# Kernel optimization log

Measured on AMD Instinct MI355X. Metric: run time of the kernel, lower is better.

## Reference

```python
"""Hybrid decoder trunk with parallel head groups (Hymba-style integration).

Each of DEPTH layers:
  h = RMSNorm(x)
  p = h @ W_in  (one combined input projection; columns split among all head groups)
    short-conv group (4 heads x 64):    y_A = B * causal_dwconv3(C * h_A)
    chunked spatial-gating group (4x64): y_B = u * (tril(W_s) v_chunk + b), chunks of 128
    stick-breaking attention (8 x 64):  y_C = sum_{s<t} beta_ts prod_{s<j<t}(1-beta_tj) v_s
  per-group RMSNorm, concat over head groups -> @ W_out, residual add
  h2 = RMSNorm(x); gated MLP with causal depthwise width-3 conv between up-projection
  and activation; residual add
Final RMSNorm.

Inputs:  x (BATCH, SEQ, D_MODEL) float32 plus per-layer stacked parameters.
Output:  (BATCH, SEQ, D_MODEL).
"""
import math
import jax, jax.numpy as jnp
from jax import lax
import numpy as np

D_MODEL = 1024
BATCH = 1
SEQ = 16384
DEPTH = 4

HEAD_DIM = 64
CONV_HEADS = 4
CONV_WIDTH = CONV_HEADS * HEAD_DIM
SGU_HEADS = 4
SGU_WIDTH = SGU_HEADS * HEAD_DIM
SB_HEADS = 8
SB_WIDTH = SB_HEADS * HEAD_DIM
D_MIX = CONV_WIDTH + SGU_WIDTH + SB_WIDTH
CHUNK = 128
SB_BLOCK = 128
CONV_K = 3
D_FF = 2816
EPS = 1e-6
IN_SIZES = (CONV_WIDTH, CONV_WIDTH, CONV_WIDTH,
            SGU_WIDTH, SGU_WIDTH,
            SB_WIDTH, SB_WIDTH, SB_WIDTH)
IN_COLS = sum(IN_SIZES)
IN_SPLITS = tuple(int(s) for s in np.cumsum(IN_SIZES)[:-1])
OUT_SPLITS = (CONV_WIDTH, CONV_WIDTH + SGU_WIDTH)


def rmsnorm(x, g):
    xf = x.astype(jnp.float32)
    y = xf * lax.rsqrt(jnp.mean(xf * xf, axis=-1, keepdims=True) + EPS)
    return (y * g.astype(jnp.float32)).astype(x.dtype)


def causal_dwconv(x, w):
    S = x.shape[1]
    xp = jnp.pad(x, ((0, 0), (CONV_K - 1, 0), (0, 0)))
    y = w[0] * xp[:, 0:S]
    for i in range(1, CONV_K):
        y = y + w[i] * xp[:, i:i + S]
    return y


def spatial_gating(u, v, g_norm, w_s, b_s):
    Bsz, S, _ = v.shape
    v = rmsnorm(v, g_norm)
    vc = v.reshape(Bsz, S // CHUNK, CHUNK, SGU_HEADS, HEAD_DIM)
    mask = jnp.tril(jnp.ones((CHUNK, CHUNK), dtype=w_s.dtype))
    mixed = jnp.einsum('hts,bcshd->bcthd', w_s * mask, vc)
    mixed = mixed + b_s.T[None, None, :, :, None]
    return u * mixed.reshape(Bsz, S, SGU_WIDTH)


def stick_breaking_attention(q, k, v):
    Bsz, S, H, Dh = q.shape
    f32 = jnp.float32
    q = (q.astype(f32) * (1.0 / math.sqrt(Dh))).transpose(0, 2, 1, 3)
    k = k.astype(f32).transpose(0, 2, 1, 3)
    v = v.astype(f32).transpose(0, 2, 1, 3)
    n_blocks = S // SB_BLOCK
    t_idx = jnp.arange(SB_BLOCK)[:, None]
    s_idx = jnp.arange(SB_BLOCK)[None, :]

    def query_block(i):
        q_blk = lax.dynamic_slice_in_dim(q, i * SB_BLOCK, SB_BLOCK, axis=2)

        def key_step(n, carry):
            acc, log_surv = carry
            j = i - n
            k_blk = lax.dynamic_slice_in_dim(k, j * SB_BLOCK, SB_BLOCK, axis=2)
            v_blk = lax.dynamic_slice_in_dim(v, j * SB_BLOCK, SB_BLOCK, axis=2)
            z = jnp.einsum('bhtd,bhsd->bhts', q_blk, k_blk)
            valid = (j < i) | (s_idx < t_idx)
            log_1mb = jnp.where(valid, jax.nn.log_sigmoid(-z), 0.0)
            suffix = lax.cumsum(log_1mb, axis=3, reverse=True) - log_1mb
            log_w = jax.nn.log_sigmoid(z) + suffix + log_surv[..., None]
            w = jnp.where(valid, jnp.exp(log_w), 0.0)
            acc = acc + jnp.einsum('bhts,bhsd->bhtd', w, v_blk)
            return acc, log_surv + jnp.sum(log_1mb, axis=-1)

        init = (jnp.zeros((Bsz, H, SB_BLOCK, Dh), f32),
                jnp.zeros((Bsz, H, SB_BLOCK), f32))
        acc, _ = lax.fori_loop(0, i + 1, key_step, init)
        return acc

    out = lax.map(query_block, jnp.arange(n_blocks))
    return out.transpose(1, 0, 3, 2, 4).reshape(Bsz, S, H * Dh)


def setup_inputs(seed: int = 0) -> dict:
    key = jax.random.key(seed)
    ks = jax.random.split(key, 16)
    n = jax.random.normal
    f32 = jnp.float32
    return {
        "x": n(ks[0], (BATCH, SEQ, D_MODEL), f32),
        "norm_mix": 1.0 + 0.05 * n(ks[1], (DEPTH, D_MODEL), f32),
        "w_in": n(ks[2], (DEPTH, D_MODEL, IN_COLS), f32) * D_MODEL ** -0.5,
        "conv_w": n(ks[3], (DEPTH, CONV_K, CONV_WIDTH), f32) * CONV_K ** -0.5,
        "sgu_norm": 1.0 + 0.05 * n(ks[4], (DEPTH, SGU_WIDTH), f32),
        "sgu_w": n(ks[5], (DEPTH, SGU_HEADS, CHUNK, CHUNK), f32) * CHUNK ** -0.5,
        "sgu_b": 1.0 + 0.1 * n(ks[6], (DEPTH, SGU_HEADS, CHUNK), f32),
        "out_norm": 1.0 + 0.05 * n(ks[7], (DEPTH, D_MIX), f32),
        "w_out": n(ks[8], (DEPTH, D_MIX, D_MODEL), f32) * D_MIX ** -0.5,
        "norm_ffn": 1.0 + 0.05 * n(ks[9], (DEPTH, D_MODEL), f32),
        "w_up": n(ks[10], (DEPTH, D_MODEL, 2 * D_FF), f32) * D_MODEL ** -0.5,
        "ffn_conv": n(ks[11], (DEPTH, CONV_K, 2 * D_FF), f32) * CONV_K ** -0.5,
        "w_down": n(ks[12], (DEPTH, D_FF, D_MODEL), f32) * D_FF ** -0.5,
        "norm_final": 1.0 + 0.05 * n(ks[13], (D_MODEL,), f32),
    }


def reference(x, norm_mix, w_in, conv_w, sgu_norm, sgu_w, sgu_b, out_norm, w_out,
              norm_ffn, w_up, ffn_conv, w_down, norm_final):
    Bsz, S, _ = x.shape
    for l in range(DEPTH):
        h = rmsnorm(x, norm_mix[l])
        p = h @ w_in[l]
        gb, gc, hc, u, vs, q, k, v = jnp.split(p, IN_SPLITS, axis=-1)
        y_conv = gb * causal_dwconv(gc * hc, conv_w[l])
        y_sgu = spatial_gating(u, vs, sgu_norm[l], sgu_w[l], sgu_b[l])
        y_sb = stick_breaking_attention(
            q.reshape(Bsz, S, SB_HEADS, HEAD_DIM),
            k.reshape(Bsz, S, SB_HEADS, HEAD_DIM),
            v.reshape(Bsz, S, SB_HEADS, HEAD_DIM)).astype(x.dtype)
        g_a, g_b, g_c = jnp.split(out_norm[l], OUT_SPLITS)
        y = jnp.concatenate([rmsnorm(y_conv, g_a), rmsnorm(y_sgu, g_b),
                             rmsnorm(y_sb, g_c)], axis=-1)
        x = x + y @ w_out[l]
        h2 = rmsnorm(x, norm_ffn[l])
        gu = causal_dwconv(h2 @ w_up[l], ffn_conv[l])
        g, up = jnp.split(gu, 2, axis=-1)
        x = x + (jax.nn.silu(g) * up) @ w_down[l]
    return rmsnorm(x, norm_final)
```

## Files before the change

kernel.hip:

```cpp
#include <hip/hip_runtime.h>
#include <hip/hip_cooperative_groups.h>
#include <cstdio>
#include <cstdint>
namespace cg = cooperative_groups;
namespace pg8 {
#define PG8_LAS __attribute__((address_space(3)))
typedef unsigned short bf16_t;
typedef short bf16x8 __attribute__((ext_vector_type(8)));
typedef float f32x4 __attribute__((ext_vector_type(4)));
typedef unsigned u32x4 __attribute__((ext_vector_type(4)));
typedef unsigned u32x2 __attribute__((ext_vector_type(2)));
constexpr int BM = 256, BK = 64, HALF = 128, HTB = HALF * BK * 2  , STAGE_BYTES = 8 * HTB, NXCD = 8, WGM = 8;

__host__ __device__ __forceinline__ int lds_byte(int r, int c) { const int st = (r >> 4) * 2 + (c >> 5), rr = r & 15, cc = c & 31, ob = rr * 64 + cc * 2; return st * 1024 + (ob ^ (((ob >> 9) & 1) << 5)); }
__host__ __device__ __forceinline__ void stage_rc(int b, int& R, int& C) { const int st = b / 1024, sb = b % 1024, swz = sb ^ (((sb >> 9) & 1) << 5); R = (st >> 1) * 16 + swz / 64; C = (st & 1) * 32 + (swz % 64) / 2; }
__host__ __device__ __forceinline__ int perm32(int rho) { const int n = rho >> 4, i = rho & 15; return 8 * (i >> 2) + 4 * n + (i & 3); }

struct Unit { int pm, pn; };
struct Gemm { const bf16_t* A; const bf16_t* Bt; int M, N, K; int arows; };

struct StaticOrder {
    int nM, nN, nwg, G, c;
    __host__ __device__ void init(int M, int N, int G_, int c_) { nM = M / BM; nN = N / BM; nwg = nM * nN; G = G_; c = c_; }
    __host__ __device__ bool next(int i, Unit& u) const {
        const long L = (long)i * G + c; if (L >= nwg) return false;
        int wgid = (int)L; { const int q = nwg / NXCD, r = nwg % NXCD, xcd = wgid % NXCD, off = wgid / NXCD; wgid = (xcd < r ? xcd * (q + 1) : r * (q + 1) + (xcd - r) * q) + off; }
        const int nig = WGM * nN, gid = wgid / nig, fm = gid * WGM, gsz = (nM - fm) < WGM ? (nM - fm) : WGM;
        u.pm = fm + ((wgid % nig) % gsz); u.pn = (wgid % nig) / gsz; return true;
    }
    __device__ __forceinline__ void a_ready(const Unit&) const {}
    __device__ __forceinline__ void done(const Unit&) const {}
};

__device__ __forceinline__ unsigned cvt_pk_bf16(float lo, float hi) { unsigned r; asm volatile("v_cvt_pk_bf16_f32 %0, %1, %2" : "=v"(r) : "v"(lo), "v"(hi)); return r; }
struct EpiScaleBf16 {
    static constexpr bool PERM = true, AFTER_DRAIN = false, PERMA = false;
    bf16_t* O; int ldc; const float* part; PG8_LAS float* rsl;
    __device__ __forceinline__ void operator()(const f32x4 (&acc)[2][2][4][2], const Unit& u, int wr, int wc, int fr, int fq) const {
        { const int t = (wr * 4 + wc) * 64 + fq * 16 + fr;
          if (t < 256) { const __attribute__((address_space(1))) f32x4* pp = (const __attribute__((address_space(1))) f32x4*)(part + (size_t)(u.pm * BM + t) * 16); const f32x4 a = pp[0], b = pp[1], c = pp[2], d = pp[3];
              const f32x4 s4 = (a + b) + (c + d); const float ss = (s4[0] + s4[1]) + (s4[2] + s4[3]); rsl[t] = __builtin_amdgcn_rsqf(ss * (1.0f / 1024.0f) + 1e-6f); } }
        asm volatile("s_waitcnt lgkmcnt(0)" ::: "memory"); __builtin_amdgcn_s_barrier(); asm volatile("" ::: "memory");
        const int row0 = u.pm * BM + wr * 64 + fr; const int col0 = u.pn * BM + wc * 32 + 8 * fq;
#pragma unroll
        for (int ai = 0; ai < 2; ++ai)
#pragma unroll
            for (int m = 0; m < 4; ++m) { const int row = row0 + ai * HALF + m * 16;
                const float rs = rsl[ai * HALF + wr * 64 + m * 16 + fr];
                bf16_t* rowp = O + (size_t)row * ldc + col0;
#pragma unroll
                for (int bj = 0; bj < 2; ++bj) { const f32x4 v0 = acc[ai][bj][m][0] * rs, v1 = acc[ai][bj][m][1] * rs;
                    u32x4 w; w.x = cvt_pk_bf16(v0[0], v0[1]); w.y = cvt_pk_bf16(v0[2], v0[3]); w.z = cvt_pk_bf16(v1[0], v1[1]); w.w = cvt_pk_bf16(v1[2], v1[3]);
                    *(__attribute__((address_space(1))) u32x4*)(rowp + bj * HALF) = w; } }
    }
};
struct EpiResid {
    static constexpr bool PERM = true, AFTER_DRAIN = false, PERMA = false;
    bf16_t* xb; float* part;
    __device__ __forceinline__ void operator()(const f32x4 (&acc)[2][2][4][2], const Unit& u, int wr, int wc, int fr, int fq) const {
        const int row0 = u.pm * BM + wr * 64 + fr; const int col0 = u.pn * BM + wc * 32 + 8 * fq;
        u32x4 pre[3][2];
#define PG8_RLOAD(g_) do { const size_t o_ = (size_t)(row0 + ((g_) >> 2) * HALF + ((g_) & 3) * 16) * 1024 + col0; \
            pre[(g_) % 3][0] = *(const __attribute__((address_space(1))) u32x4*)(xb + o_); pre[(g_) % 3][1] = *(const __attribute__((address_space(1))) u32x4*)(xb + o_ + HALF); } while (0)
        PG8_RLOAD(0); PG8_RLOAD(1);
#pragma unroll
        for (int g = 0; g < 8; ++g) { const int ai = g >> 2, m = g & 3;
            if (g + 2 < 8) PG8_RLOAD(g + 2);
            asm volatile("" ::: "memory");
            const int row = row0 + ai * HALF + m * 16; const size_t off = (size_t)row * 1024 + col0; float ss = 0.f;
#pragma unroll
            for (int bj = 0; bj < 2; ++bj) { const u32x4 b = pre[g % 3][bj];
                const f32x4 b0 = {__uint_as_float(b.x << 16), __uint_as_float(b.x & 0xffff0000u), __uint_as_float(b.y << 16), __uint_as_float(b.y & 0xffff0000u)};
                const f32x4 b1 = {__uint_as_float(b.z << 16), __uint_as_float(b.z & 0xffff0000u), __uint_as_float(b.w << 16), __uint_as_float(b.w & 0xffff0000u)};
                const f32x4 v0 = acc[ai][bj][m][0] + b0, v1 = acc[ai][bj][m][1] + b1;
                ss += (v0[0] * v0[0] + v0[1] * v0[1]) + (v0[2] * v0[2] + v0[3] * v0[3]) + (v1[0] * v1[0] + v1[1] * v1[1]) + (v1[2] * v1[2] + v1[3] * v1[3]);
                u32x4 w; w.x = cvt_pk_bf16(v0[0], v0[1]); w.y = cvt_pk_bf16(v0[2], v0[3]); w.z = cvt_pk_bf16(v1[0], v1[1]); w.w = cvt_pk_bf16(v1[2], v1[3]);
                *(__attribute__((address_space(1))) u32x4*)(xb + off + bj * HALF) = w; }
            ss += __shfl_xor(ss, 16); ss += __shfl_xor(ss, 32);
            if (fq == 0) ((__attribute__((address_space(1))) float*)part)[(size_t)row * 16 + u.pn * 4 + wc] = ss;
            asm volatile("" ::: "memory"); }
#undef PG8_RLOAD
    }
};
#define PG8_DPP(oldv, srcv, ctrl) __builtin_bit_cast(float, __builtin_amdgcn_update_dpp(__builtin_bit_cast(int, (float)(oldv)), __builtin_bit_cast(int, (float)(srcv)), (ctrl), 0xf, 0xf, false))
struct EpiGate {
    static constexpr bool PERM = true, AFTER_DRAIN = false, PERMA = true;
    bf16_t* Aout; const float* part; const float* fconv; PG8_LAS float* xch;
    __device__ __forceinline__ void operator()(f32x4 (&acc)[2][2][4][2], const Unit& u, int wr, int wc, int fr, int fq) const {
        PG8_LAS float* rsl = xch + 2048;
        { const int t = (wr * 4 + wc) * 64 + fq * 16 + fr;
          if (t < 256) { const int row = u.pm * 254 - 2 + t; const bool ok = row >= 0 && row < 16384; const int rc = ok ? row : 0;
              const __attribute__((address_space(1))) f32x4* pp = (const __attribute__((address_space(1))) f32x4*)(part + (size_t)rc * 16); const f32x4 a = pp[0], b = pp[1], c = pp[2], d = pp[3];
              const f32x4 s4 = (a + b) + (c + d); const float ss = (s4[0] + s4[1]) + (s4[2] + s4[3]);
              rsl[t] = ok ? __builtin_amdgcn_rsqf(ss * (1.0f / 1024.0f) + 1e-6f) : 0.f; } }
        asm volatile("s_waitcnt lgkmcnt(0)" ::: "memory"); __builtin_amdgcn_s_barrier(); asm volatile("" ::: "memory");
        const int ccol = wc * 32 + 8 * fq;
#pragma unroll
        for (int ai = 0; ai < 2; ++ai) { const f32x4 rs4 = *(const PG8_LAS f32x4*)(rsl + ai * HALF + wr * 64 + 4 * fr);
#pragma unroll
            for (int m = 0; m < 4; ++m)
#pragma unroll
                for (int bj = 0; bj < 2; ++bj) { acc[ai][bj][m][0] *= rs4[m]; acc[ai][bj][m][1] *= rs4[m]; } }
        if (fr == 15) {
#pragma unroll
            for (int ai = 0; ai < 2; ++ai)
#pragma unroll
                for (int bj = 0; bj < 2; ++bj)
#pragma unroll
                    for (int n = 0; n < 2; ++n) { *(PG8_LAS f32x4*)(xch + ((2 * ai + wr) * 2 + 0) * 256 + bj * HALF + ccol + 4 * n) = acc[ai][bj][2][n]; *(PG8_LAS f32x4*)(xch + ((2 * ai + wr) * 2 + 1) * 256 + bj * HALF + ccol + 4 * n) = acc[ai][bj][3][n]; }
        }
        asm volatile("s_waitcnt lgkmcnt(0)" ::: "memory"); __builtin_amdgcn_s_barrier(); asm volatile("" ::: "memory");
        const int ch0 = u.pn * HALF + ccol;
#pragma unroll
        for (int ai = 0; ai < 2; ++ai) {
            const int grp = 2 * ai + wr;
            u32x2 keep[4];
#pragma unroll
            for (int n = 0; n < 2; ++n) {
                asm volatile("" ::: "memory");
                const float* fw = fconv + ch0 + 4 * n;
                const f32x4 wg0 = *(const __attribute__((address_space(1))) f32x4*)(fw), wg1 = *(const __attribute__((address_space(1))) f32x4*)(fw + 5632), wg2 = *(const __attribute__((address_space(1))) f32x4*)(fw + 2 * 5632);
                const f32x4 wu0 = *(const __attribute__((address_space(1))) f32x4*)(fw + 2816), wu1 = *(const __attribute__((address_space(1))) f32x4*)(fw + 5632 + 2816), wu2 = *(const __attribute__((address_space(1))) f32x4*)(fw + 2 * 5632 + 2816);
                f32x4 g62 = {0.f, 0.f, 0.f, 0.f}, g63 = g62, u62 = g62, u63 = g62;
                if (grp > 0) { const PG8_LAS float* xb_ = xch + ((grp - 1) * 2) * 256 + ccol + 4 * n;
                    g62 = *(const PG8_LAS f32x4*)(xb_); g63 = *(const PG8_LAS f32x4*)(xb_ + 256); u62 = *(const PG8_LAS f32x4*)(xb_ + HALF); u63 = *(const PG8_LAS f32x4*)(xb_ + 256 + HALF); }
                float o[4][4];
#pragma unroll
                for (int j = 0; j < 4; ++j) {
                    const float g0 = acc[ai][0][0][n][j], g1 = acc[ai][0][1][n][j], g2 = acc[ai][0][2][n][j], g3 = acc[ai][0][3][n][j];
                    const float u0 = acc[ai][1][0][n][j], u1 = acc[ai][1][1][n][j], u2 = acc[ai][1][2][n][j], u3 = acc[ai][1][3][n][j];
                    const float gm1 = PG8_DPP(g63[j], g3, 0x111), gm2 = PG8_DPP(g62[j], g2, 0x111);
                    const float um1 = PG8_DPP(u63[j], u3, 0x111), um2 = PG8_DPP(u62[j], u2, 0x111);
                    const float G0 = wg0[j] * gm2 + wg1[j] * gm1 + wg2[j] * g0, G1 = wg0[j] * gm1 + wg1[j] * g0 + wg2[j] * g1, G2 = wg0[j] * g0 + wg1[j] * g1 + wg2[j] * g2, G3 = wg0[j] * g1 + wg1[j] * g2 + wg2[j] * g3;
                    const float U0 = wu0[j] * um2 + wu1[j] * um1 + wu2[j] * u0, U1 = wu0[j] * um1 + wu1[j] * u0 + wu2[j] * u1, U2 = wu0[j] * u0 + wu1[j] * u1 + wu2[j] * u2, U3 = wu0[j] * u1 + wu1[j] * u2 + wu2[j] * u3;
                    o[0][j] = G0 * __builtin_amdgcn_rcpf(1.0f + __expf(-G0)) * U0; o[1][j] = G1 * __builtin_amdgcn_rcpf(1.0f + __expf(-G1)) * U1;
                    o[2][j] = G2 * __builtin_amdgcn_rcpf(1.0f + __expf(-G2)) * U2; o[3][j] = G3 * __builtin_amdgcn_rcpf(1.0f + __expf(-G3)) * U3; }
#pragma unroll
                for (int m = 0; m < 4; ++m) { const int r = ai * HALF + wr * 64 + 4 * fr + m, row = u.pm * 254 - 2 + r;
                    u32x2 w; w.x = cvt_pk_bf16(o[m][0], o[m][1]); w.y = cvt_pk_bf16(o[m][2], o[m][3]);
                    if (n == 0) keep[m] = w;
                    else if (r >= 2 && row < 16384) { u32x4 w4; w4.x = keep[m].x; w4.y = keep[m].y; w4.z = w.x; w4.w = w.y; *(__attribute__((address_space(1))) u32x4*)(Aout + (size_t)row * 2816 + ch0) = w4; } }
            }
        }
    }
};
template <class Epi, class Sched, bool ALIGN_EPI = false, bool SP2 = false>
__device__ __forceinline__ void gemm_phase(PG8_LAS unsigned char* lds, const Gemm g, const Sched& S, const Epi& E) {
    int tid = threadIdx.x; asm volatile("" : "+v"(tid));
    const int wid = __builtin_amdgcn_readfirstlane(tid >> 6), lane = tid & 63, wr = wid >> 2, wc = wid & 3, fr = lane & 15, fq = lane >> 4;
    const int K = g.K, nt = K / BK;
    unsigned voffA[2], voffB[2];
#pragma unroll
    for (int i = 0; i < 2; ++i) { int R, C; stage_rc(tid * 16 + i * 8192, R, C); const int Rb = Epi::PERM ? ((R & ~31) + perm32(R & 31)) : R;
        const int Ra = Epi::PERMA ? ((R & ~63) + 4 * (R & 15) + ((R >> 4) & 3)) : R;
        voffA[i] = (unsigned)(Ra * K + C) * 2u; voffB[i] = (unsigned)(Rb * K + C) * 2u; }
    const size_t kstep = (size_t)(BK * 2);
    const size_t hstep = (size_t)HALF * K * 2;
    const size_t tstep = 2 * hstep;
    const size_t tstepA = (size_t)g.arows * K * 2;
    const unsigned ldsw = (unsigned)wid * 1024u;
    const int aoff = lds_byte(wr * 64 + fr, fq * 8), boff = lds_byte(wc * 32 + fr, fq * 8);
#define PG8_SA(b, h) (((b) * 2 + (h)) * HTB)
#define PG8_SB(b, h) ((4 + (b) * 2 + (h)) * HTB)
#define PG8_STAGE(bufoff, gbase, voff) do { _Pragma("unroll") for (int _i = 0; _i < 2; ++_i) \
        __builtin_amdgcn_global_load_lds((const unsigned*)((const char*)(gbase) + (voff)[_i]), (PG8_LAS unsigned*)(lds + (bufoff) + ldsw + _i * 8192), 16, 0, 0); } while (0)
#define PG8_LDA(dst, b, h) do { _Pragma("unroll") for (int m = 0; m < 4; ++m) _Pragma("unroll") for (int k = 0; k < 2; ++k) dst[m][k] = *(const PG8_LAS bf16x8*)(lds + PG8_SA(b, h) + aoff + m * 2048 + k * 1024); } while (0)
#define PG8_LDB(dst, b, h) do { _Pragma("unroll") for (int n = 0; n < 2; ++n) _Pragma("unroll") for (int k = 0; k < 2; ++k) dst[n][k] = *(const PG8_LAS bf16x8*)(lds + PG8_SB(b, h) + boff + n * 2048 + k * 1024); } while (0)
#define PG8_MMA(ai, bj, At, Bt) do { __builtin_amdgcn_s_setprio(1); _Pragma("unroll") for (int m = 0; m < 4; ++m) _Pragma("unroll") for (int n = 0; n < 2; ++n) _Pragma("unroll") for (int k = 0; k < 2; ++k) \
        acc[ai][bj][m][n] = __builtin_amdgcn_mfma_f32_16x16x32_bf16(Bt[n][k], At[m][k], acc[ai][bj][m][n], 0, 0, 0); __builtin_amdgcn_s_setprio(0); } while (0)
#define PG8_WAIT_V(n) asm volatile("s_waitcnt vmcnt(" #n ")" ::: "memory")
#define PG8_WAIT_L(n) asm volatile("s_waitcnt lgkmcnt(" #n ")" ::: "memory")
#define PG8_BAR __builtin_amdgcn_s_barrier()
#define PG8_SCHED __builtin_amdgcn_sched_barrier(0)
    Unit cur, nxt; int ui = 0;
    if (!S.next(0, cur)) return;
    f32x4 acc[2][2][4][2];
#pragma unroll
    for (int a = 0; a < 2; ++a)
#pragma unroll
        for (int b = 0; b < 2; ++b)
#pragma unroll
            for (int m = 0; m < 4; ++m)
#pragma unroll
                for (int n = 0; n < 2; ++n) acc[a][b][m][n] = (f32x4){0.f, 0.f, 0.f, 0.f};
    bf16x8 At[4][2], B0[2][2], B1[2][2];
    const char* cA = (const char*)g.A + (size_t)cur.pm * tstepA; const char* cB = (const char*)g.Bt + (size_t)cur.pn * tstep;
    S.a_ready(cur);
    if constexpr (SP2) {
        PG8_STAGE(PG8_SB(0, 0), cB, voffB); PG8_STAGE(PG8_SB(0, 1), cB + hstep, voffB); PG8_STAGE(PG8_SA(0, 0), cA, voffA); PG8_STAGE(PG8_SA(0, 1), cA + hstep, voffA);
        if (wr == 1) PG8_BAR;
        PG8_WAIT_V(2); PG8_BAR;
        PG8_STAGE(PG8_SB(1, 0), cB + kstep, voffB); PG8_STAGE(PG8_SA(1, 0), cA + kstep, voffA); PG8_STAGE(PG8_SB(1, 1), cB + hstep + kstep, voffB);
        PG8_WAIT_V(6); PG8_BAR;
    } else {
        PG8_STAGE(PG8_SB(0, 0), cB, voffB); PG8_STAGE(PG8_SA(0, 0), cA, voffA); PG8_STAGE(PG8_SB(0, 1), cB + hstep, voffB); PG8_STAGE(PG8_SA(0, 1), cA + hstep, voffA);
        if (wr == 1) PG8_BAR;
        PG8_WAIT_V(4); PG8_BAR;
        PG8_STAGE(PG8_SB(1, 0), cB + kstep, voffB); PG8_STAGE(PG8_SA(1, 0), cA + kstep, voffA); PG8_STAGE(PG8_SB(1, 1), cB + hstep + kstep, voffB);
        PG8_WAIT_V(6); PG8_BAR;
    }
    for (;;) {
        const bool has_next = S.next(ui + 1, nxt);
        const char* nA = has_next ? (const char*)g.A + (size_t)nxt.pm * tstepA : cA; const char* nB = has_next ? (const char*)g.Bt + (size_t)nxt.pn * tstep : cB;
        for (int t = 0; t < nt; t += 2) {
            const bool last = (t == nt - 2);
            const char* a1 = cA + (size_t)(t + 1) * kstep;
            const char* a2 = last ? nA : cA + (size_t)(t + 2) * kstep; const char* b2 = last ? nB : cB + (size_t)(t + 2) * kstep;
            const char* a3 = a2 + kstep; const char* b3 = b2 + kstep;
            if (last && has_next) S.a_ready(nxt);
            if constexpr (SP2) {
            PG8_LDB(B0, 0, 0); PG8_LDB(B1, 0, 1); PG8_SCHED; PG8_LDA(At, 0, 0); PG8_STAGE(PG8_SA(1, 1), a1 + hstep, voffA);
            PG8_WAIT_V(8); PG8_WAIT_L(0); PG8_BAR; PG8_MMA(0, 0, At, B0); PG8_MMA(0, 1, At, B1); PG8_BAR; PG8_SCHED;
            PG8_LDA(At, 0, 1); PG8_STAGE(PG8_SB(0, 0), b2, voffB); PG8_STAGE(PG8_SB(0, 1), b2 + hstep, voffB); PG8_STAGE(PG8_SA(0, 0), a2, voffA);
            PG8_WAIT_V(8); PG8_WAIT_L(0); PG8_BAR; PG8_MMA(1, 0, At, B0); PG8_MMA(1, 1, At, B1); PG8_BAR; PG8_SCHED;
            PG8_LDB(B0, 1, 0); PG8_LDB(B1, 1, 1); PG8_SCHED; PG8_LDA(At, 1, 0); PG8_STAGE(PG8_SA(0, 1), a2 + hstep, voffA);
            PG8_WAIT_V(8); PG8_WAIT_L(0); PG8_BAR; PG8_MMA(0, 0, At, B0); PG8_MMA(0, 1, At, B1); PG8_BAR; PG8_SCHED;
            PG8_LDA(At, 1, 1); PG8_STAGE(PG8_SB(1, 0), b3, voffB); PG8_STAGE(PG8_SB(1, 1), b3 + hstep, voffB); PG8_STAGE(PG8_SA(1, 0), a3, voffA);
            PG8_WAIT_V(8); PG8_WAIT_L(0); PG8_BAR; PG8_MMA(1, 0, At, B0); PG8_MMA(1, 1, At, B1); PG8_BAR; PG8_SCHED;
            } else {
            PG8_LDB(B0, 0, 0); PG8_SCHED; PG8_LDA(At, 0, 0); PG8_STAGE(PG8_SA(1, 1), a1 + hstep, voffA);
            PG8_WAIT_L(8); PG8_BAR; PG8_WAIT_L(0); PG8_MMA(0, 0, At, B0); PG8_BAR; PG8_SCHED;
            PG8_LDB(B1, 0, 1); PG8_STAGE(PG8_SB(0, 0), b2, voffB);
            PG8_BAR; PG8_WAIT_L(0); PG8_MMA(0, 1, At, B1); PG8_BAR;
            PG8_LDA(At, 0, 1); PG8_STAGE(PG8_SA(0, 0), a2, voffA);
            PG8_BAR; PG8_WAIT_L(0); PG8_MMA(1, 0, At, B0); PG8_BAR; PG8_SCHED;
            PG8_STAGE(PG8_SB(0, 1), b2 + hstep, voffB);
            PG8_WAIT_V(6); PG8_BAR; PG8_MMA(1, 1, At, B1); PG8_BAR;
            PG8_LDB(B0, 1, 0); PG8_SCHED; PG8_LDA(At, 1, 0); PG8_STAGE(PG8_SA(0, 1), a2 + hstep, voffA);
            PG8_WAIT_L(8); PG8_BAR; PG8_WAIT_L(0); PG8_MMA(0, 0, At, B0); PG8_BAR; PG8_SCHED;
            PG8_LDB(B1, 1, 1); PG8_STAGE(PG8_SB(1, 0), b3, voffB);
            PG8_BAR; PG8_WAIT_L(0); PG8_MMA(0, 1, At, B1); PG8_BAR;
            PG8_LDA(At, 1, 1); PG8_STAGE(PG8_SA(1, 0), a3, voffA);
            PG8_BAR; PG8_WAIT_L(0); PG8_MMA(1, 0, At, B0); PG8_BAR; PG8_SCHED;
            PG8_STAGE(PG8_SB(1, 1), b3 + hstep, voffB);
            PG8_WAIT_V(6); PG8_BAR; PG8_MMA(1, 1, At, B1); PG8_BAR;
            }
        }
        if constexpr (ALIGN_EPI) { if (wr == 0) PG8_BAR; }
        if constexpr (!Epi::AFTER_DRAIN) { E(acc, cur, wr, wc, fr, fq); S.done(cur); }
        if (!has_next) break;
#pragma unroll
        for (int a = 0; a < 2; ++a)
#pragma unroll
            for (int b = 0; b < 2; ++b)
#pragma unroll
                for (int m = 0; m < 4; ++m)
#pragma unroll
                    for (int n = 0; n < 2; ++n) acc[a][b][m][n] = (f32x4){0.f, 0.f, 0.f, 0.f};
        cur = nxt; cA = nA; cB = nB; ++ui;
        if constexpr (ALIGN_EPI) { if (wr == 1) PG8_BAR; }
    }
    PG8_WAIT_V(0);
    if constexpr (!ALIGN_EPI) { if (wr == 0) PG8_BAR; }
    PG8_BAR;
    if constexpr (Epi::AFTER_DRAIN) { E.fused(acc, cur, wr, wc, fr, fq, lds, wid, lane); S.done(cur); }
#undef PG8_SA
#undef PG8_SB
#undef PG8_STAGE
#undef PG8_LDA
#undef PG8_LDB
#undef PG8_MMA
#undef PG8_WAIT_V
#undef PG8_WAIT_L
#undef PG8_BAR
#undef PG8_SCHED
}
}
constexpr int S = 16384, DM = 1024, DEPTH = 4, NIN = 2816, DFF = 2816, NUP = 5632;
constexpr float EPS = 1e-6f;
constexpr int NWAVES = 8, NTHR = 512;
constexpr size_t MiB = 1u << 20;
constexpr size_t WS_WIN = 1 * MiB, WS_WOUT = 23 * MiB, WS_WUP = 31 * MiB, WS_WDN = 75 * MiB;
constexpr size_t WS_PART = 97 * MiB;
constexpr size_t WS_XB = 98 * MiB + 4096;
constexpr size_t WS_P = 131 * MiB;
constexpr size_t WS_Y = 219 * MiB;
constexpr size_t WS_GU = 131 * MiB;
constexpr size_t WS_A = 219 * MiB;
constexpr size_t WS_END = 307 * MiB;
constexpr int LDS_BYTES = 147456;
#define LAS __attribute__((address_space(3)))
typedef unsigned short bf16;
typedef unsigned v4u __attribute__((ext_vector_type(4)));
typedef unsigned v2u __attribute__((ext_vector_type(2)));
typedef float f32x4 __attribute__((ext_vector_type(4)));
typedef float f32x16 __attribute__((ext_vector_type(16)));
typedef short bf16x8 __attribute__((ext_vector_type(8)));
#define LDS_WAIT() asm volatile("s_waitcnt lgkmcnt(0)" ::: "memory")
__device__ __forceinline__ unsigned pk2(float lo, float hi) { return pg8::cvt_pk_bf16(lo, hi); }
__device__ __forceinline__ float bflo(unsigned u) { return __uint_as_float(u << 16); }
__device__ __forceinline__ float bfhi(unsigned u) { return __uint_as_float(u & 0xffff0000u); }
__device__ __forceinline__ float bf1(bf16 v) { return __uint_as_float((unsigned)v << 16); }
#define WS_DPP(v, ctrl) __builtin_bit_cast(float, __builtin_amdgcn_update_dpp(0, __builtin_bit_cast(int, (float)(v)), (ctrl), 0xf, 0xf, true))
__device__ __forceinline__ float wave_sum(float v) {
    v += WS_DPP(v, 0xB1); v += WS_DPP(v, 0x4E); v += WS_DPP(v, 0x141); v += WS_DPP(v, 0x140);
    const int iv = __builtin_bit_cast(int, v);
    const float a = __builtin_bit_cast(float, __builtin_amdgcn_readlane(iv, 0)), b = __builtin_bit_cast(float, __builtin_amdgcn_readlane(iv, 16));
    const float c = __builtin_bit_cast(float, __builtin_amdgcn_readlane(iv, 32)), d = __builtin_bit_cast(float, __builtin_amdgcn_readlane(iv, 48));
    return (a + b) + (c + d);
}

__device__ __forceinline__ void cvt_item(const float* W, int K, int N, bf16* WT, const float* gain, int mode, LAS float* scr, int item, int lane) {
    const int nblk = N / 32, kb = item / nblk, nb = item % nblk, k0 = 64 * kb, n0 = 32 * nb;
    float wv[32];
#pragma unroll
    for (int i = 0; i < 32; ++i) { const int kk = 2 * i + (lane >> 5); wv[i] = ((const __attribute__((address_space(1))) float*)W)[(size_t)(k0 + kk) * N + n0 + (lane & 31)]; }
#pragma unroll
    for (int i = 0; i < 32; ++i) { const int kk = 2 * i + (lane >> 5); const float g = gain ? ((const __attribute__((address_space(1))) float*)gain)[k0 + kk] : 1.0f; scr[kk * 33 + (lane & 31)] = wv[i] * g; }
    LDS_WAIT(); asm volatile("" ::: "memory");
    const float cs = (mode == 1 && n0 >= 1280 && n0 < 1792) ? 0.125f * 1.4426950408889634f : 1.0f;
    int rb = n0;
    if (mode == 2) { rb = (n0 < DFF) ? 256 * (n0 / 128) + (n0 % 128) : 256 * ((n0 - DFF) / 128) + 128 + ((n0 - DFF) % 128); }
    const int c = lane & 7;
#pragma unroll
    for (int j = 0; j < 4; ++j) { const int n = (lane >> 3) + 8 * j; const LAS float* s = scr + (8 * c) * 33 + n;
        v4u o; o.x = pk2(s[0 * 33] * cs, s[1 * 33] * cs); o.y = pk2(s[2 * 33] * cs, s[3 * 33] * cs); o.z = pk2(s[4 * 33] * cs, s[5 * 33] * cs); o.w = pk2(s[6 * 33] * cs, s[7 * 33] * cs);
        *(__attribute__((address_space(1))) v4u*)(WT + (size_t)(rb + n) * K + k0 + 8 * c) = o; }
    LDS_WAIT(); asm volatile("" ::: "memory");
}

typedef __attribute__((address_space(1))) unsigned gu32;
#define XB_TMO      128
#define XB_XCNT(j)  (256  + 64 * (j))
#define XB_XSUB(j)  (1280 + 64 * (j))
#define XB_XGEN(j)  (2304 + 64 * (j))
#define XB_TOP      3328
#define XB_TOPGEN   3392
#define XCD_BAR_WORDS 3456
#define XB_SPIN_CAP (1u << 18)

__device__ __forceinline__ unsigned xb_ld(unsigned* p)              { return __hip_atomic_load(p, __ATOMIC_RELAXED, __HIP_MEMORY_SCOPE_AGENT); }
__device__ __forceinline__ unsigned xb_add(unsigned* p, unsigned v) { return __hip_atomic_fetch_add(p, v, __ATOMIC_RELAXED, __HIP_MEMORY_SCOPE_AGENT); }
__device__ __forceinline__ unsigned xb_xcc_id() { return (unsigned)__builtin_amdgcn_s_getreg((3 << 11) | 20) & 0xFu; }
#define XB_SPIN(cond, bar) do { unsigned _sp = 0; while (cond) { __builtin_amdgcn_s_sleep(1); \
    if ((++_sp & 255u) == 0u) { if (xb_ld(&(bar)[XB_TMO])) break; if (_sp > XB_SPIN_CAP) { atomicAdd(&(bar)[XB_TMO], 1u); break; } } } } while (0)

struct XcdBarrier {
    unsigned* bar; unsigned x;
    volatile LAS unsigned* st;
};

__device__ __forceinline__ XcdBarrier xcd_barrier_post(unsigned* bar, volatile LAS unsigned* st) {
    XcdBarrier b; b.bar = bar; b.x = xb_xcc_id(); b.st = st;
    if (threadIdx.x == 0) (void)xb_add(&bar[XB_XCNT(b.x)], 1u);
    return b;
}
__device__ __forceinline__ void xcd_barrier_complete(unsigned* bar, unsigned x, unsigned& nloc, unsigned& nx) {
    const unsigned G = gridDim.x * gridDim.y * gridDim.z;
    unsigned sum, cnt, mine, sp = 0u;
    for (;;) {
        sum = 0u; cnt = 0u; mine = 0u;
#pragma unroll
        for (unsigned j = 0; j < 16; ++j) { const unsigned c = xb_ld(&bar[XB_XCNT(j)]); sum += c; cnt += (c > 0u) ? 1u : 0u; mine = (j == x) ? c : mine; }
        if (sum == G) break;
        __builtin_amdgcn_s_sleep(1);
        if ((++sp & 255u) == 0u) { if (xb_ld(&bar[XB_TMO])) break; if (sp > XB_SPIN_CAP) { atomicAdd(&bar[XB_TMO], 1u); break; } }
    }
    nloc = mine > 0u ? mine : 1u; nx = cnt > 0u ? cnt : 1u;
}

__device__ __forceinline__ void xcd_barrier(const XcdBarrier& b) {
    asm volatile("s_waitcnt vmcnt(0)" ::: "memory");
    __syncthreads();
    if (threadIdx.x == 0) {
        unsigned* bar = b.bar;
        __builtin_amdgcn_s_waitcnt(0);
        unsigned nloc = b.st[0], nx = b.st[1];
        if (nloc == 0u) { xcd_barrier_complete(bar, b.x, nloc, nx); b.st[0] = nloc; b.st[1] = nx; }
        const unsigned old = xb_add(&bar[XB_XSUB(b.x)], 1u);
        const unsigned gen = old / nloc;
        if (old + 1u == (gen + 1u) * nloc) {
            __builtin_amdgcn_fence(__ATOMIC_RELEASE, "agent");
            asm volatile("s_waitcnt vmcnt(0)" ::: "memory");
            const unsigned og = xb_add(&bar[XB_TOP], 1u);
            const unsigned tg = og / nx;
            if (og + 1u == (tg + 1u) * nx) xb_add(&bar[XB_TOPGEN], 1u);
            else XB_SPIN(xb_ld(&bar[XB_TOPGEN]) == tg, bar);
            __builtin_amdgcn_fence(__ATOMIC_ACQUIRE, "agent");
            xb_add(&bar[XB_XGEN(b.x)], 1u);
            asm volatile("s_waitcnt vmcnt(0)" ::: "memory");
        } else {
            XB_SPIN(xb_ld(&bar[XB_XGEN(b.x)]) == gen, bar);
            __builtin_amdgcn_fence(__ATOMIC_ACQUIRE, "agent");
            asm volatile("s_waitcnt vmcnt(0)" ::: "memory");
        }
    }
    __syncthreads();
}

struct CvtSrc { const float *w_in, *w_out, *w_up, *w_down, *norm_mix, *out_norm, *norm_ffn; bf16 *Win_t, *Wout_t, *Wup_t, *Wdn_t; };
__device__ __forceinline__ void cvt_layer_item(const CvtSrc& c, int l, int r, LAS float* scr, int lane) {
    const float* W; bf16* WT; const float* gain; int K, N, mode;
    if (r < 1408) { W = c.w_in + (size_t)l * DM * NIN; K = DM; N = NIN; WT = c.Win_t + (size_t)l * NIN * DM; gain = c.norm_mix + l * DM; mode = 1; }
    else if (r < 1920) { r -= 1408; W = c.w_out + (size_t)l * DM * DM; K = DM; N = DM; WT = c.Wout_t + (size_t)l * DM * DM; gain = c.out_norm + l * DM; mode = 0; }
    else if (r < 4736) { r -= 1920; W = c.w_up + (size_t)l * DM * NUP; K = DM; N = NUP; WT = c.Wup_t + (size_t)l * NUP * DM; gain = c.norm_ffn + l * DM; mode = 2; }
    else { r -= 4736; W = c.w_down + (size_t)l * DFF * DM; K = DFF; N = DM; WT = c.Wdn_t + (size_t)l * DM * DFF; gain = nullptr; mode = 0; }
    cvt_item(W, K, N, WT, gain, mode, scr, r, lane);
}
__device__ __forceinline__ const float* ldptr(const volatile LAS unsigned* PT, int k) {
    const unsigned lo = __builtin_amdgcn_readfirstlane(PT[2 * k]), hi = __builtin_amdgcn_readfirstlane(PT[2 * k + 1]);
    return (const float*)(const __attribute__((address_space(1))) float*)(((unsigned long long)hi << 32) | lo);
}
struct Args { const float* in[14]; float* out; unsigned char* ws; };

__device__ __forceinline__ void norm_store_rows(const LAS float* tile, bf16* Y, int t0, int coff, int wave, int lane) {
#pragma unroll 2
    for (int i = 0; i < 8; ++i) { const int r = wave * 8 + i; const f32x4 v = *(const LAS f32x4*)(tile + r * 260 + lane * 4);
        const float ss = wave_sum((v[0] * v[0] + v[1] * v[1]) + (v[2] * v[2] + v[3] * v[3]));
        const float rs = __builtin_amdgcn_rsqf(ss * (1.0f / 256.0f) + EPS);
        v2u o; o.x = pk2(v[0] * rs, v[1] * rs); o.y = pk2(v[2] * rs, v[3] * rs);
        *(__attribute__((address_space(1))) v2u*)(Y + (size_t)(t0 + r) * DM + coff + lane * 4) = o; }
}

__device__ __forceinline__ void mixer_unit(LAS unsigned char* lds, int unit, const bf16* P, bf16* Y, const float* conv_w, const float* sgu_norm, const float* sgu_w, const float* sgu_b, int tid, int wave, int lane) {
    const int t0 = unit * 64;
    asm volatile("" : "+v"(tid), "+v"(lane));
    LAS bf16* vnT = (LAS bf16*)lds;
    LAS float* tile = (LAS float*)(lds + 69632);
    LAS float* sm_ss = (LAS float*)(lds + 69632 + 66560);
    {
        const int hd = wave, r = lane & 31, h = lane >> 5;
        const int pr = (r & 0x13) | ((r & 4) << 1) | ((r & 8) >> 1);
        LAS bf16* Vt = (LAS bf16*)(lds + wave * 5120);
        bf16x8 atri[2];
#pragma unroll
        for (int sI = 0; sI < 2; ++sI) { v4u t;
            t.x = ((16 * sI + 8 * h + 0 > pr) ? 0x3F80u : 0u) | ((16 * sI + 8 * h + 1 > pr) ? 0x3F800000u : 0u); t.y = ((16 * sI + 8 * h + 2 > pr) ? 0x3F80u : 0u) | ((16 * sI + 8 * h + 3 > pr) ? 0x3F800000u : 0u);
            t.z = ((16 * sI + 8 * h + 4 > pr) ? 0x3F80u : 0u) | ((16 * sI + 8 * h + 5 > pr) ? 0x3F800000u : 0u); t.w = ((16 * sI + 8 * h + 6 > pr) ? 0x3F80u : 0u) | ((16 * sI + 8 * h + 7 > pr) ? 0x3F800000u : 0u);
            atri[sI] = __builtin_bit_cast(bf16x8, t); }
        f32x16 oacc[2][2];
        bf16x8 kfn[4]; v4u vvn[4];
        { const bf16* kp = P + (size_t)(t0 + 32 + pr) * NIN + 1792 + hd * 64 + 8 * h;
#pragma unroll
          for (int ks = 0; ks < 4; ++ks) kfn[ks] = *(const __attribute__((address_space(1))) bf16x8*)(kp + 16 * ks);
#pragma unroll
          for (int i = 0; i < 4; ++i) vvn[i] = *(const __attribute__((address_space(1))) v4u*)(P + (size_t)(t0 + 32 + (lane >> 3) + 8 * i) * NIN + 2304 + hd * 64 + 8 * (lane & 7)); }
        LAS bf16x8* Qs = (LAS bf16x8*)(lds + 40960 + wave * 8192);
#pragma unroll
        for (int ks = 0; ks < 4; ++ks) { Qs[ks * 64 + lane] = *(const __attribute__((address_space(1))) bf16x8*)(P + (size_t)(t0 + r) * NIN + 1280 + hd * 64 + 16 * ks + 8 * h); Qs[(4 + ks) * 64 + lane] = *(const __attribute__((address_space(1))) bf16x8*)(P + (size_t)(t0 + 32 + r) * NIN + 1280 + hd * 64 + 16 * ks + 8 * h); }
#pragma unroll
        for (int a = 0; a < 2; ++a)
#pragma unroll
            for (int b = 0; b < 2; ++b) oacc[a][b] = (f32x16){};
        float lsA = 0.f, lsB = 0.f; bool actA = true, actB = true;
#define SB_CHAIN(Z, O0, O1, LS, DIAGV) do { \
            f32x16 cin; float Lv[16]; \
            _Pragma("unroll") for (int jj = 0; jj < 16; ++jj) { const float zz = Z[jj]; const float ex = __builtin_amdgcn_exp2f(-fabsf(zz)); const float lsig = fminf(zz, 0.f) - __builtin_amdgcn_logf(1.0f + ex); \
                Lv[jj] = lsig - zz; cin[jj] = lsig + LS; } \
            if (DIAGV) { _Pragma("unroll") for (int jj = 0; jj < 16; ++jj) { const int keyl = 16 * (jj >> 3) + 8 * h + (jj & 7); Lv[jj] = (keyl < r) ? Lv[jj] : 0.f; } } \
            float rowsum = 0.f; unsigned lh[8], ll[8]; \
            _Pragma("unroll") for (int j = 0; j < 16; j += 2) { rowsum += Lv[j] + Lv[j + 1]; \
                const unsigned hp = pk2(Lv[j], Lv[j + 1]); lh[j >> 1] = hp; ll[j >> 1] = pk2(Lv[j] - bflo(hp), Lv[j + 1] - bfhi(hp)); } \
            const bf16x8 bh0 = __builtin_bit_cast(bf16x8, (v4u){lh[0], lh[1], lh[2], lh[3]}), bh1 = __builtin_bit_cast(bf16x8, (v4u){lh[4], lh[5], lh[6], lh[7]}); \
            const bf16x8 bl0 = __builtin_bit_cast(bf16x8, (v4u){ll[0], ll[1], ll[2], ll[3]}), bl1 = __builtin_bit_cast(bf16x8, (v4u){ll[4], ll[5], ll[6], ll[7]}); \
            f32x16 lw = __builtin_amdgcn_mfma_f32_32x32x16_bf16(atri[0], bh0, cin, 0, 0, 0); \
            lw = __builtin_amdgcn_mfma_f32_32x32x16_bf16(atri[1], bh1, lw, 0, 0, 0); \
            lw = __builtin_amdgcn_mfma_f32_32x32x16_bf16(atri[0], bl0, lw, 0, 0, 0); \
            lw = __builtin_amdgcn_mfma_f32_32x32x16_bf16(atri[1], bl1, lw, 0, 0, 0); \
            float wv[16]; \
            _Pragma("unroll") for (int jj = 0; jj < 16; ++jj) wv[jj] = __builtin_amdgcn_exp2f(lw[jj]); \
            if (DIAGV) { _Pragma("unroll") for (int jj = 0; jj < 16; ++jj) { const int keyl = 16 * (jj >> 3) + 8 * h + (jj & 7); wv[jj] = (keyl < r) ? wv[jj] : 0.f; } } \
            unsigned wp[8]; \
            _Pragma("unroll") for (int j = 0; j < 16; j += 2) wp[j >> 1] = pk2(wv[j], wv[j + 1]); \
            const bf16x8 w0 = __builtin_bit_cast(bf16x8, (v4u){wp[0], wp[1], wp[2], wp[3]}), w1 = __builtin_bit_cast(bf16x8, (v4u){wp[4], wp[5], wp[6], wp[7]}); \
            const LAS bf16* vr = Vt + r * 40 + 8 * h; \
            O0 = __builtin_amdgcn_mfma_f32_32x32x16_bf16(*(const LAS bf16x8*)(vr), w0, O0, 0, 0, 0); \
            O0 = __builtin_amdgcn_mfma_f32_32x32x16_bf16(*(const LAS bf16x8*)(vr + 16), w1, O0, 0, 0, 0); \
            O1 = __builtin_amdgcn_mfma_f32_32x32x16_bf16(*(const LAS bf16x8*)(vr + 32 * 40), w0, O1, 0, 0, 0); \
            O1 = __builtin_amdgcn_mfma_f32_32x32x16_bf16(*(const LAS bf16x8*)(vr + 32 * 40 + 16), w1, O1, 0, 0, 0); \
            LS += rowsum + __shfl_xor(rowsum, 32); } while (0)
        for (int k0 = t0 + 32;; k0 -= 32) {
            const bool doA = actA && (k0 <= t0);
            f32x16 zB = {}, zA = {};
            if (actB) {
#pragma unroll
                for (int ks = 0; ks < 4; ++ks) zB = __builtin_amdgcn_mfma_f32_32x32x16_bf16(kfn[ks], Qs[(4 + ks) * 64 + lane], zB, 0, 0, 0); }
            if (doA) {
#pragma unroll
                for (int ks = 0; ks < 4; ++ks) zA = __builtin_amdgcn_mfma_f32_32x32x16_bf16(kfn[ks], Qs[ks * 64 + lane], zA, 0, 0, 0); }
#pragma unroll
            for (int i = 0; i < 4; ++i) { const int key = (lane >> 3) + 8 * i, c = lane & 7; const v4u vv = vvn[i];
                LAS bf16* vd = Vt + (8 * c) * 40 + key;
                vd[0] = (bf16)(vv.x & 0xffffu); vd[40] = (bf16)(vv.x >> 16); vd[80] = (bf16)(vv.y & 0xffffu); vd[120] = (bf16)(vv.y >> 16);
                vd[160] = (bf16)(vv.z & 0xffffu); vd[200] = (bf16)(vv.z >> 16); vd[240] = (bf16)(vv.w & 0xffffu); vd[280] = (bf16)(vv.w >> 16); }
            if (k0 >= 32) { const bf16* kp = P + (size_t)(k0 - 32 + pr) * NIN + 1792 + hd * 64 + 8 * h;
#pragma unroll
                for (int ks = 0; ks < 4; ++ks) kfn[ks] = *(const __attribute__((address_space(1))) bf16x8*)(kp + 16 * ks);
#pragma unroll
                for (int i = 0; i < 4; ++i) vvn[i] = *(const __attribute__((address_space(1))) v4u*)(P + (size_t)(k0 - 32 + (lane >> 3) + 8 * i) * NIN + 2304 + hd * 64 + 8 * (lane & 7)); }
            if (actB) { const bool dg = (k0 == t0 + 32); SB_CHAIN(zB, oacc[1][0], oacc[1][1], lsB, dg);
                if (__builtin_amdgcn_ballot_w64(lsB > -150.1f) == 0ull) actB = false; }
            if (doA) { const bool dg = (k0 == t0); SB_CHAIN(zA, oacc[0][0], oacc[0][1], lsA, dg);
                if (__builtin_amdgcn_ballot_w64(lsA > -150.1f) == 0ull) actA = false; }
            if (k0 < 32 || !(actA || actB)) break;
        }
#undef SB_CHAIN
#pragma unroll
        for (int qh = 0; qh < 2; ++qh) { float ss = 0.f;
#pragma unroll
            for (int j = 0; j < 16; ++j) ss += oacc[qh][0][j] * oacc[qh][0][j] + oacc[qh][1][j] * oacc[qh][1][j];
            ss += __shfl_xor(ss, 32);
            if (h == 0) sm_ss[(32 * qh + r) * 8 + hd] = ss; }
        LDS_WAIT(); __syncthreads();
#pragma unroll
        for (int qh = 0; qh < 2; ++qh) {
            const f32x4 sa = *(const LAS f32x4*)(sm_ss + (32 * qh + r) * 8), sb = *(const LAS f32x4*)(sm_ss + (32 * qh + r) * 8 + 4);
            const float tot = ((sa[0] + sa[1]) + (sa[2] + sa[3])) + ((sb[0] + sb[1]) + (sb[2] + sb[3]));
            const float rs = __builtin_amdgcn_rsqf(tot * (1.0f / 512.0f) + EPS);
            bf16* yp = Y + (size_t)(t0 + 32 * qh + r) * DM + 512 + hd * 64 + 4 * h;
#pragma unroll
            for (int db = 0; db < 2; ++db)
#pragma unroll
                for (int g4 = 0; g4 < 4; ++g4) { const f32x16& o = oacc[qh][db]; v2u w; w.x = pk2(o[4 * g4 + 0] * rs, o[4 * g4 + 1] * rs); w.y = pk2(o[4 * g4 + 2] * rs, o[4 * g4 + 3] * rs);
                    *(__attribute__((address_space(1))) v2u*)(yp + 32 * db + 8 * g4) = w; }
        }
    }
    const int c8 = (tid & 31) * 8, rg = tid >> 5, tb = t0 + 4 * rg;
    v4u gb[4], gc[6], hc[6];
#pragma unroll
    for (int i = 0; i < 6; ++i) { const int t = tb - 2 + i; const bool ok = t >= 0; const bf16* rp = P + (size_t)(ok ? t : 0) * NIN;
        gc[i] = ok ? *(const __attribute__((address_space(1))) v4u*)(rp + 256 + c8) : (v4u){0u, 0u, 0u, 0u}; hc[i] = ok ? *(const __attribute__((address_space(1))) v4u*)(rp + 512 + c8) : (v4u){0u, 0u, 0u, 0u};
        if (i >= 2) gb[i - 2] = *(const __attribute__((address_space(1))) v4u*)(rp + c8); }
    const int tc = t0 & ~127, dt = t0 - tc, ns = dt + 64;
    v2u uu[16];
#pragma unroll
    for (int i = 0; i < 16; ++i) { const int s = wave + 8 * i; uu[i] = (s < ns) ? *(const __attribute__((address_space(1))) v2u*)(P + (size_t)(tc + s) * NIN + 1024 + lane * 4) : (v2u){0u, 0u}; }
    const int h = wave >> 1, rh = wave & 1, r32 = lane & 31, hi = lane >> 5;
    const int tcl = dt + 32 * rh + r32;
    const int nk = (dt + 32 * rh + 32) >> 4;
    f32x4 wa[8], wb[8];
    { const float* wrow = sgu_w + ((size_t)h * 128 + tcl) * 128;
#pragma unroll
      for (int ks = 0; ks < 8; ++ks) { const int s0 = ks * 16 + 8 * hi; if (ks < nk) { wa[ks] = *(const __attribute__((address_space(1))) f32x4*)(wrow + s0); wb[ks] = *(const __attribute__((address_space(1))) f32x4*)(wrow + s0 + 4); } else { wa[ks] = (f32x4){0.f, 0.f, 0.f, 0.f}; wb[ks] = wa[ks]; } } }
    {
        float w0[8], w1[8], w2[8];
        { const f32x4 a0 = *(const __attribute__((address_space(1))) f32x4*)(conv_w + c8), a1 = *(const __attribute__((address_space(1))) f32x4*)(conv_w + c8 + 4), b0 = *(const __attribute__((address_space(1))) f32x4*)(conv_w + 256 + c8), b1 = *(const __attribute__((address_space(1))) f32x4*)(conv_w + 256 + c8 + 4), d0 = *(const __attribute__((address_space(1))) f32x4*)(conv_w + 512 + c8), d1 = *(const __attribute__((address_space(1))) f32x4*)(conv_w + 512 + c8 + 4);
#pragma unroll
          for (int e = 0; e < 4; ++e) { w0[e] = a0[e]; w0[4 + e] = a1[e]; w1[e] = b0[e]; w1[4 + e] = b1[e]; w2[e] = d0[e]; w2[4 + e] = d1[e]; } }
        float pr_[6][8];
#pragma unroll
        for (int i = 0; i < 6; ++i) { const unsigned ga[4] = {gc[i].x, gc[i].y, gc[i].z, gc[i].w}, ha[4] = {hc[i].x, hc[i].y, hc[i].z, hc[i].w};
#pragma unroll
            for (int e = 0; e < 4; ++e) { pr_[i][2 * e] = bflo(ga[e]) * bflo(ha[e]); pr_[i][2 * e + 1] = bfhi(ga[e]) * bfhi(ha[e]); } }
#pragma unroll
        for (int i = 0; i < 4; ++i) { const unsigned ba[4] = {gb[i].x, gb[i].y, gb[i].z, gb[i].w}; float o[8];
#pragma unroll
            for (int e = 0; e < 4; ++e) { o[2 * e] = bflo(ba[e]) * (w0[2 * e] * pr_[i][2 * e] + w1[2 * e] * pr_[i + 1][2 * e] + w2[2 * e] * pr_[i + 2][2 * e]);
                o[2 * e + 1] = bfhi(ba[e]) * (w0[2 * e + 1] * pr_[i][2 * e + 1] + w1[2 * e + 1] * pr_[i + 1][2 * e + 1] + w2[2 * e + 1] * pr_[i + 2][2 * e + 1]); }
            LAS f32x4* tp = (LAS f32x4*)(tile + (4 * rg + i) * 260 + c8); tp[0] = (f32x4){o[0], o[1], o[2], o[3]}; tp[1] = (f32x4){o[4], o[5], o[6], o[7]}; }
    }
    LDS_WAIT(); __syncthreads();
    norm_store_rows(tile, Y, t0, 0, wave, lane);
    { const f32x4 g = *(const __attribute__((address_space(1))) f32x4*)(sgu_norm + lane * 4);
#pragma unroll
      for (int i = 0; i < 16; ++i) { const int s = wave + 8 * i;
        if (s < ns) { const v2u u = uu[i];
        const float v0 = bflo(u.x), v1 = bfhi(u.x), v2 = bflo(u.y), v3 = bfhi(u.y);
        const float ss = wave_sum((v0 * v0 + v1 * v1) + (v2 * v2 + v3 * v3)); const float rs = __builtin_amdgcn_rsqf(ss * (1.0f / 256.0f) + EPS);
        const unsigned a = pk2(v0 * rs * g[0], v1 * rs * g[1]), b = pk2(v2 * rs * g[2], v3 * rs * g[3]);
        vnT[(lane * 4 + 0) * 136 + s] = (bf16)(a & 0xffffu); vnT[(lane * 4 + 1) * 136 + s] = (bf16)(a >> 16); vnT[(lane * 4 + 2) * 136 + s] = (bf16)(b & 0xffffu); vnT[(lane * 4 + 3) * 136 + s] = (bf16)(b >> 16); } } }
    float ug0[16], ug1[16], bbv[16];
#pragma unroll
    for (int j = 0; j < 16; ++j) { const int rl = 32 * rh + (j & 3) + 8 * (j >> 2) + 4 * hi; const bf16* up = P + (size_t)(t0 + rl) * NIN + 768 + h * 64;
        ug0[j] = bf1(((const __attribute__((address_space(1))) bf16*)up)[r32]); ug1[j] = bf1(((const __attribute__((address_space(1))) bf16*)up)[32 + r32]); bbv[j] = ((const __attribute__((address_space(1))) float*)sgu_b)[h * 128 + dt + rl]; }
    LDS_WAIT(); __syncthreads();
    {
        f32x16 o0 = {}, o1 = {};
#pragma unroll
        for (int ks = 0; ks < 8; ++ks) if (ks < nk) { const int s0 = ks * 16 + 8 * hi;
            float wv[8] = {wa[ks][0], wa[ks][1], wa[ks][2], wa[ks][3], wb[ks][0], wb[ks][1], wb[ks][2], wb[ks][3]};
#pragma unroll
            for (int i = 0; i < 8; ++i) wv[i] = (s0 + i <= tcl) ? wv[i] : 0.f;
            v4u ap; ap.x = pk2(wv[0], wv[1]); ap.y = pk2(wv[2], wv[3]); ap.z = pk2(wv[4], wv[5]); ap.w = pk2(wv[6], wv[7]);
            const bf16x8 af = __builtin_bit_cast(bf16x8, ap);
            const bf16x8 b0 = *(const LAS bf16x8*)(vnT + (h * 64 + r32) * 136 + s0), b1 = *(const LAS bf16x8*)(vnT + (h * 64 + 32 + r32) * 136 + s0);
            o0 = __builtin_amdgcn_mfma_f32_32x32x16_bf16(af, b0, o0, 0, 0, 0);
            o1 = __builtin_amdgcn_mfma_f32_32x32x16_bf16(af, b1, o1, 0, 0, 0); }
#pragma unroll
        for (int j = 0; j < 16; ++j) { const int rl = 32 * rh + (j & 3) + 8 * (j >> 2) + 4 * hi;
            tile[rl * 260 + h * 64 + r32] = ug0[j] * (o0[j] + bbv[j]);
            tile[rl * 260 + h * 64 + 32 + r32] = ug1[j] * (o1[j] + bbv[j]); }
    }
    LDS_WAIT(); __syncthreads();
    norm_store_rows(tile, Y, t0, 256, wave, lane);
    LDS_WAIT(); __syncthreads();
}

__device__ __forceinline__ void ffn_gate_phase(const bf16* GU, bf16* A, const float* fconv, int hf, int gtid, int gthreads) {
    for (int it = gtid; it < 256 * 176; it += gthreads) { const int rb = it / 176, cgp = it % 176, pnl = cgp >> 4, cc = (cgp & 15) * 8, ch = 1408 * hf + 128 * pnl + cc;
        float wg[3][8], wu[3][8];
#pragma unroll
        for (int i = 0; i < 3; ++i) { const f32x4 a0 = *(const __attribute__((address_space(1))) f32x4*)(fconv + (size_t)i * NUP + ch), a1 = *(const __attribute__((address_space(1))) f32x4*)(fconv + (size_t)i * NUP + ch + 4), b0 = *(const __attribute__((address_space(1))) f32x4*)(fconv + (size_t)i * NUP + DFF + ch), b1 = *(const __attribute__((address_space(1))) f32x4*)(fconv + (size_t)i * NUP + DFF + ch + 4);
#pragma unroll
            for (int e = 0; e < 4; ++e) { wg[i][e] = a0[e]; wg[i][4 + e] = a1[e]; wu[i][e] = b0[e]; wu[i][4 + e] = b1[e]; } }
        float g2[8], g1[8], u2[8], u1[8];
#pragma unroll
        for (int e = 0; e < 8; ++e) { g2[e] = g1[e] = u2[e] = u1[e] = 0.f; }
        for (int r = -2; r < 64; ++r) { const int t = 64 * rb + r; float g0[8], u0[8];
            if (t >= 0) { const v4u gv = *(const __attribute__((address_space(1))) v4u*)(GU + (size_t)t * NIN + 256 * pnl + cc), uv = *(const __attribute__((address_space(1))) v4u*)(GU + (size_t)t * NIN + 256 * pnl + 128 + cc);
                g0[0] = bflo(gv.x); g0[1] = bfhi(gv.x); g0[2] = bflo(gv.y); g0[3] = bfhi(gv.y); g0[4] = bflo(gv.z); g0[5] = bfhi(gv.z); g0[6] = bflo(gv.w); g0[7] = bfhi(gv.w);
                u0[0] = bflo(uv.x); u0[1] = bfhi(uv.x); u0[2] = bflo(uv.y); u0[3] = bfhi(uv.y); u0[4] = bflo(uv.z); u0[5] = bfhi(uv.z); u0[6] = bflo(uv.w); u0[7] = bfhi(uv.w); }
            else {
#pragma unroll
                for (int e = 0; e < 8; ++e) { g0[e] = 0.f; u0[e] = 0.f; } }
            if (r >= 0) { float o[8];
#pragma unroll
                for (int e = 0; e < 8; ++e) { const float G = wg[0][e] * g2[e] + wg[1][e] * g1[e] + wg[2][e] * g0[e], U = wu[0][e] * u2[e] + wu[1][e] * u1[e] + wu[2][e] * u0[e];
                    o[e] = G * __builtin_amdgcn_rcpf(1.0f + __expf(-G)) * U; }
                v4u ov; ov.x = pk2(o[0], o[1]); ov.y = pk2(o[2], o[3]); ov.z = pk2(o[4], o[5]); ov.w = pk2(o[6], o[7]);
                *(__attribute__((address_space(1))) v4u*)(A + (size_t)t * DFF + ch) = ov; }
#pragma unroll
            for (int e = 0; e < 8; ++e) { g2[e] = g1[e]; g1[e] = g0[e]; u2[e] = u1[e]; u1[e] = u0[e]; } }
    }
}
__global__ void __launch_bounds__(NTHR, 2) hybrid_fwd(Args args) {
    extern __shared__ __attribute__((aligned(16))) unsigned char lds_raw[];
    LAS unsigned char* lds = (LAS unsigned char*)lds_raw;
    cg::grid_group grid = cg::this_grid();
    volatile LAS unsigned* MISC = (volatile LAS unsigned*)(lds + LDS_BYTES - 64);
    volatile LAS unsigned* PT = (volatile LAS unsigned*)(lds + LDS_BYTES - 256);
    if (threadIdx.x < 16) MISC[threadIdx.x] = 0u;
    if (threadIdx.x == 0) {
#define PUTP(k) { const unsigned long long v_ = (unsigned long long)args.in[k]; PT[2 * (k)] = (unsigned)v_; PT[2 * (k) + 1] = (unsigned)(v_ >> 32); }
        PUTP(0) PUTP(1) PUTP(2) PUTP(3) PUTP(4) PUTP(5) PUTP(6) PUTP(7) PUTP(8) PUTP(9) PUTP(10) PUTP(11) PUTP(12) PUTP(13)
#undef PUTP
    }
    __syncthreads();
    XcdBarrier xbar = xcd_barrier_post((unsigned*)args.ws, MISC);
    const int tid = threadIdx.x, lane = tid & 63, wave = __builtin_amdgcn_readfirstlane(tid >> 6);
    const int G = gridDim.x, bx = blockIdx.x;
    const int gw = bx * NWAVES + wave, NGW = G * NWAVES;
    unsigned char* ws = args.ws;
#define INP(k) ldptr(PT, (k))
#define MAKE_CS() const CvtSrc cs{INP(2), INP(8), INP(10), INP(12), INP(1), INP(7), INP(9), Win_t, Wout_t, Wup_t, Wdn_t}
    float* xo = args.out;
#define PHASE_PTRS() unsigned char* w_ = ws; float* xcur = xo; asm volatile("" : "+s"(w_), "+s"(xcur)); \
    w_ = (unsigned char*)(__attribute__((address_space(1))) unsigned char*)w_; xcur = (float*)(__attribute__((address_space(1))) float*)xcur;     \
    bf16* Win_t = (bf16*)(w_ + WS_WIN); bf16* Wout_t = (bf16*)(w_ + WS_WOUT); bf16* Wup_t = (bf16*)(w_ + WS_WUP); bf16* Wdn_t = (bf16*)(w_ + WS_WDN); \
    float* part = (float*)(w_ + WS_PART); bf16* XB = (bf16*)(w_ + WS_XB); bf16* P = (bf16*)(w_ + WS_P); bf16* Y = (bf16*)(w_ + WS_Y); bf16* A = (bf16*)(w_ + WS_A); \
    (void)Win_t; (void)Wout_t; (void)Wup_t; (void)Wdn_t; (void)part; (void)XB; (void)P; (void)Y; (void)A; (void)xcur

    for (int step = -1; step < 5 * DEPTH; ++step) {
        const int l = step < 0 ? 0 : step / 5, ph = step < 0 ? -1 : step % 5;
        int cvt_layer = -1, cvt_first = 0, cvt_n = 0, cvt_nu = 0;
        if (ph < 0) {
            PHASE_PTRS(); const float* x_in = INP(0);
            int gw_ = gw, lane_ = lane; asm volatile("" : "+s"(gw_), "+v"(lane_));
            for (int m = gw_; m < S; m += NGW) { const __attribute__((address_space(1))) f32x4* xr = (const __attribute__((address_space(1))) f32x4*)(x_in + (size_t)m * DM) + lane_; f32x4 v[4]; float ss = 0.f;
#pragma unroll
                for (int j = 0; j < 4; ++j) { v[j] = xr[64 * j]; ss += (v[j][0] * v[j][0] + v[j][1] * v[j][1]) + (v[j][2] * v[j][2] + v[j][3] * v[j][3]); }
                ss = wave_sum(ss);
                __attribute__((address_space(1))) v2u* o8 = (__attribute__((address_space(1))) v2u*)(XB + (size_t)m * DM) + lane_;
#pragma unroll
                for (int j = 0; j < 4; ++j) { v2u o; o.x = pk2(v[j][0], v[j][1]); o.y = pk2(v[j][2], v[j][3]); o8[64 * j] = o; }
                if (lane_ < 16) ((__attribute__((address_space(1))) float*)part)[(size_t)m * 16 + lane_] = lane_ == 0 ? ss : 0.f; }
            cvt_layer = 0; cvt_first = 0; cvt_n = 6144; cvt_nu = 0;
        } else if (ph == 0) {
            PHASE_PTRS(); pg8::Gemm g{XB, Win_t + (size_t)l * NIN * DM, S, NIN, DM, 256}; pg8::StaticOrder So; So.init(S, NIN, G, bx);
            pg8::EpiScaleBf16 E{P, NIN, part, (LAS float*)(lds + 131072 + 8192)};
            pg8::gemm_phase<pg8::EpiScaleBf16, pg8::StaticOrder, true, true>(lds, g, So, E);
            if (l + 1 < DEPTH) { cvt_layer = l + 1; cvt_first = 0; cvt_n = 1920; cvt_nu = (S / 256) * (NIN / 256); }
        } else if (ph == 1) {
            PHASE_PTRS();
            for (int u = bx; u < S / 64; u += G)
                mixer_unit(lds, u, P, Y, INP(3) + l * 3 * 256, INP(4) + l * 256, INP(5) + (size_t)l * 4 * 128 * 128, INP(6) + l * 4 * 128, tid, wave, lane);
        } else if (ph == 2) {
            PHASE_PTRS(); pg8::Gemm g{Y, Wout_t + (size_t)l * DM * DM, S, DM, DM, 256}; pg8::StaticOrder So; So.init(S, DM, G, bx);
            pg8::EpiResid E{XB, part};
            pg8::gemm_phase<pg8::EpiResid, pg8::StaticOrder, true, true>(lds, g, So, E);
        } else if (ph == 3) {
            PHASE_PTRS(); pg8::Gemm g{XB - 2 * DM, Wup_t + (size_t)l * NUP * DM, 65 * 256, NUP, DM, 254}; pg8::StaticOrder So; So.init(65 * 256, NUP, G, bx);
            pg8::EpiGate E{A, part, INP(11) + (size_t)l * 3 * NUP, (LAS float*)(lds + 131072)};
            pg8::gemm_phase<pg8::EpiGate, pg8::StaticOrder, true, true>(lds, g, So, E);
            if (l + 1 < DEPTH) { cvt_layer = l + 1; cvt_first = 1920; cvt_n = 4224; cvt_nu = 65 * (NUP / 256); }
        } else {
            PHASE_PTRS(); pg8::Gemm g{A, Wdn_t + (size_t)l * DM * DFF, S, DM, DFF, 256}; pg8::StaticOrder So; So.init(S, DM, G, bx);
            pg8::EpiResid E{XB, part};
            pg8::gemm_phase<pg8::EpiResid, pg8::StaticOrder, true, true>(lds, g, So, E);
        }
        if (cvt_layer >= 0) {
            const int first_idle = cvt_nu > 0 ? cvt_nu - ((cvt_nu + G - 1) / G - 1) * G : 0; const bool some_idle = first_idle < G;
            if (!some_idle || bx >= first_idle) { const int nw = (some_idle ? G - first_idle : G) * NWAVES, iw = (some_idle ? bx - first_idle : bx) * NWAVES + wave;
                PHASE_PTRS(); LAS float* scr = (LAS float*)(lds + wave * 16384); int lane_ = lane; asm volatile("" : "+v"(lane_));
                MAKE_CS(); for (int it = iw; it < cvt_n; it += nw) cvt_layer_item(cs, cvt_layer, cvt_first + it, scr, lane_); } }
        if (step < 0) grid.sync(); else xcd_barrier(xbar);
    }
    { const float* nfin = INP(13); const bf16* XBf = (const bf16*)(ws + WS_XB);
      for (int m = gw; m < S; m += NGW) { const __attribute__((address_space(1))) v2u* xr = (const __attribute__((address_space(1))) v2u*)(XBf + (size_t)m * DM) + lane; f32x4 v[4]; float ss = 0.f;
#pragma unroll
        for (int j = 0; j < 4; ++j) { const v2u u = xr[64 * j]; v[j] = (f32x4){bflo(u.x), bfhi(u.x), bflo(u.y), bfhi(u.y)}; ss += (v[j][0] * v[j][0] + v[j][1] * v[j][1]) + (v[j][2] * v[j][2] + v[j][3] * v[j][3]); }
        const float rs = __builtin_amdgcn_rsqf(wave_sum(ss) * (1.0f / 1024.0f) + EPS);
        __attribute__((address_space(1))) f32x4* orow = (__attribute__((address_space(1))) f32x4*)(xo + (size_t)m * DM) + lane;
#pragma unroll
        for (int j = 0; j < 4; ++j) { const f32x4 g = *((const __attribute__((address_space(1))) f32x4*)nfin + lane + 64 * j); orow[64 * j] = v[j] * rs * g; } } }
}

extern "C" void kernel_launch(void* const* d_in, const int* in_sizes, int n_in, void* d_out, int out_size, void* d_ws, size_t ws_size, hipStream_t stream) {
    static int grid = 0;
    if (grid == 0) {
        if (n_in != 14 || out_size != S * DM || ws_size < WS_END) { fprintf(stderr, "kernel_launch: unexpected shapes / workspace (%d inputs, out %d, ws %zu)\n", n_in, out_size, ws_size); grid = -1; return; }
        int dev = 0, cus = 0, per_cu = 0;
        hipGetDevice(&dev); hipDeviceGetAttribute(&cus, hipDeviceAttributeMultiprocessorCount, dev);
        hipFuncSetAttribute((const void*)hybrid_fwd, hipFuncAttributeMaxDynamicSharedMemorySize, LDS_BYTES);
        hipOccupancyMaxActiveBlocksPerMultiprocessor(&per_cu, (const void*)hybrid_fwd, NTHR, LDS_BYTES);
        (void)hipGetLastError();
        if (per_cu < 1) per_cu = 1;
        grid = cus * 1;
    }
    if (grid < 0) return;
    hipMemsetAsync((unsigned char*)d_ws, 0, 16384, stream);
    hipMemsetAsync((unsigned char*)d_ws + WS_XB - 4096, 0, 4096, stream);
    Args a{};
    for (int i = 0; i < 14; ++i) a.in[i] = (const float*)d_in[i];
    a.out = (float*)d_out; a.ws = (unsigned char*)d_ws;
    void* kargs[] = {&a};
    hipError_t e = hipLaunchCooperativeKernel((const void*)hybrid_fwd, dim3(grid), dim3(NTHR), kargs, LDS_BYTES, stream);
    if (e != hipSuccess) fprintf(stderr, "cooperative launch failed: %s (grid %d)\n", hipGetErrorString(e), grid);
}
```

Measured before the change: 1.955 ms.

## Rework GEMM B tile mapping, stick-breaking chain, LDS swizzles, and workspace layout

Several unrelated changes land together. A WIDE B-row permutation makes each wave's output columns contiguous (64 instead of split by 128) in the scale and residual epilogues. The stick-breaking attention chain is rewritten around a survival-product form with transposed LDS reads (ds_read_tr16) and prefetched K/V fragments. The spatial-gating V tile gets an XOR swizzle to cut LDS bank conflicts. Nontemporal loads and stores are added for weight conversion and input/output streaming, the unused standalone FFN gate phase is removed, the workspace is compacted, and the barrier is moved into its own region cleared by a single memset. The rewrite risks correctness bugs in the new index mappings and in the barrier path.

```diff
diff --git a/kernel.hip b/kernel.hip
--- a/kernel.hip
+++ b/kernel.hip
@@ -34,14 +34,14 @@
 
 __device__ __forceinline__ unsigned cvt_pk_bf16(float lo, float hi) { unsigned r; asm volatile("v_cvt_pk_bf16_f32 %0, %1, %2" : "=v"(r) : "v"(lo), "v"(hi)); return r; }
 struct EpiScaleBf16 {
-    static constexpr bool PERM = true, AFTER_DRAIN = false, PERMA = false;
+    static constexpr bool PERM = true, AFTER_DRAIN = false, PERMA = false, WIDE = true;
     bf16_t* O; int ldc; const float* part; PG8_LAS float* rsl;
     __device__ __forceinline__ void operator()(const f32x4 (&acc)[2][2][4][2], const Unit& u, int wr, int wc, int fr, int fq) const {
         { const int t = (wr * 4 + wc) * 64 + fq * 16 + fr;
           if (t < 256) { const __attribute__((address_space(1))) f32x4* pp = (const __attribute__((address_space(1))) f32x4*)(part + (size_t)(u.pm * BM + t) * 16); const f32x4 a = pp[0], b = pp[1], c = pp[2], d = pp[3];
               const f32x4 s4 = (a + b) + (c + d); const float ss = (s4[0] + s4[1]) + (s4[2] + s4[3]); rsl[t] = __builtin_amdgcn_rsqf(ss * (1.0f / 1024.0f) + 1e-6f); } }
         asm volatile("s_waitcnt lgkmcnt(0)" ::: "memory"); __builtin_amdgcn_s_barrier(); asm volatile("" ::: "memory");
-        const int row0 = u.pm * BM + wr * 64 + fr; const int col0 = u.pn * BM + wc * 32 + 8 * fq;
+        const int row0 = u.pm * BM + wr * 64 + fr; const int col0 = u.pn * BM + wc * 64 + 8 * fq;
 #pragma unroll
         for (int ai = 0; ai < 2; ++ai)
 #pragma unroll
@@ -51,17 +51,17 @@
 #pragma unroll
                 for (int bj = 0; bj < 2; ++bj) { const f32x4 v0 = acc[ai][bj][m][0] * rs, v1 = acc[ai][bj][m][1] * rs;
                     u32x4 w; w.x = cvt_pk_bf16(v0[0], v0[1]); w.y = cvt_pk_bf16(v0[2], v0[3]); w.z = cvt_pk_bf16(v1[0], v1[1]); w.w = cvt_pk_bf16(v1[2], v1[3]);
-                    *(__attribute__((address_space(1))) u32x4*)(rowp + bj * HALF) = w; } }
+                    *(__attribute__((address_space(1))) u32x4*)(rowp + bj * 32) = w; } }
     }
 };
 struct EpiResid {
-    static constexpr bool PERM = true, AFTER_DRAIN = false, PERMA = false;
+    static constexpr bool PERM = true, AFTER_DRAIN = false, PERMA = false, WIDE = true;
     bf16_t* xb; float* part;
     __device__ __forceinline__ void operator()(const f32x4 (&acc)[2][2][4][2], const Unit& u, int wr, int wc, int fr, int fq) const {
-        const int row0 = u.pm * BM + wr * 64 + fr; const int col0 = u.pn * BM + wc * 32 + 8 * fq;
+        const int row0 = u.pm * BM + wr * 64 + fr; const int col0 = u.pn * BM + wc * 64 + 8 * fq;
         u32x4 pre[3][2];
 #define PG8_RLOAD(g_) do { const size_t o_ = (size_t)(row0 + ((g_) >> 2) * HALF + ((g_) & 3) * 16) * 1024 + col0; \
-            pre[(g_) % 3][0] = *(const __attribute__((address_space(1))) u32x4*)(xb + o_); pre[(g_) % 3][1] = *(const __attribute__((address_space(1))) u32x4*)(xb + o_ + HALF); } while (0)
+            pre[(g_) % 3][0] = *(const __attribute__((address_space(1))) u32x4*)(xb + o_); pre[(g_) % 3][1] = *(const __attribute__((address_space(1))) u32x4*)(xb + o_ + 32); } while (0)
         PG8_RLOAD(0); PG8_RLOAD(1);
 #pragma unroll
         for (int g = 0; g < 8; ++g) { const int ai = g >> 2, m = g & 3;
@@ -75,7 +75,7 @@
                 const f32x4 v0 = acc[ai][bj][m][0] + b0, v1 = acc[ai][bj][m][1] + b1;
                 ss += (v0[0] * v0[0] + v0[1] * v0[1]) + (v0[2] * v0[2] + v0[3] * v0[3]) + (v1[0] * v1[0] + v1[1] * v1[1]) + (v1[2] * v1[2] + v1[3] * v1[3]);
                 u32x4 w; w.x = cvt_pk_bf16(v0[0], v0[1]); w.y = cvt_pk_bf16(v0[2], v0[3]); w.z = cvt_pk_bf16(v1[0], v1[1]); w.w = cvt_pk_bf16(v1[2], v1[3]);
-                *(__attribute__((address_space(1))) u32x4*)(xb + off + bj * HALF) = w; }
+                *(__attribute__((address_space(1))) u32x4*)(xb + off + bj * 32) = w; }
             ss += __shfl_xor(ss, 16); ss += __shfl_xor(ss, 32);
             if (fq == 0) ((__attribute__((address_space(1))) float*)part)[(size_t)row * 16 + u.pn * 4 + wc] = ss;
             asm volatile("" ::: "memory"); }
@@ -84,7 +84,7 @@
 };
 #define PG8_DPP(oldv, srcv, ctrl) __builtin_bit_cast(float, __builtin_amdgcn_update_dpp(__builtin_bit_cast(int, (float)(oldv)), __builtin_bit_cast(int, (float)(srcv)), (ctrl), 0xf, 0xf, false))
 struct EpiGate {
-    static constexpr bool PERM = true, AFTER_DRAIN = false, PERMA = true;
+    static constexpr bool PERM = true, AFTER_DRAIN = false, PERMA = true, WIDE = false;
     bf16_t* Aout; const float* part; const float* fconv; PG8_LAS float* xch;
     __device__ __forceinline__ void operator()(f32x4 (&acc)[2][2][4][2], const Unit& u, int wr, int wc, int fr, int fq) const {
         PG8_LAS float* rsl = xch + 2048;
@@ -151,11 +151,12 @@
     const int K = g.K, nt = K / BK;
     unsigned voffA[2], voffB[2];
 #pragma unroll
-    for (int i = 0; i < 2; ++i) { int R, C; stage_rc(tid * 16 + i * 8192, R, C); const int Rb = Epi::PERM ? ((R & ~31) + perm32(R & 31)) : R;
+    for (int i = 0; i < 2; ++i) { int R, C; stage_rc(tid * 16 + i * 8192, R, C); const int Rb = Epi::WIDE ? (64 * (R >> 5) + perm32(R & 31)) : Epi::PERM ? ((R & ~31) + perm32(R & 31)) : R;
         const int Ra = Epi::PERMA ? ((R & ~63) + 4 * (R & 15) + ((R >> 4) & 3)) : R;
         voffA[i] = (unsigned)(Ra * K + C) * 2u; voffB[i] = (unsigned)(Rb * K + C) * 2u; }
     const size_t kstep = (size_t)(BK * 2);
     const size_t hstep = (size_t)HALF * K * 2;
+    const size_t hstepB = Epi::WIDE ? (size_t)32 * K * 2 : hstep;
     const size_t tstep = 2 * hstep;
     const size_t tstepA = (size_t)g.arows * K * 2;
     const unsigned ldsw = (unsigned)wid * 1024u;
@@ -187,16 +188,16 @@
     const char* cA = (const char*)g.A + (size_t)cur.pm * tstepA; const char* cB = (const char*)g.Bt + (size_t)cur.pn * tstep;
     S.a_ready(cur);
     if constexpr (SP2) {
-        PG8_STAGE(PG8_SB(0, 0), cB, voffB); PG8_STAGE(PG8_SB(0, 1), cB + hstep, voffB); PG8_STAGE(PG8_SA(0, 0), cA, voffA); PG8_STAGE(PG8_SA(0, 1), cA + hstep, voffA);
+        PG8_STAGE(PG8_SB(0, 0), cB, voffB); PG8_STAGE(PG8_SB(0, 1), cB + hstepB, voffB); PG8_STAGE(PG8_SA(0, 0), cA, voffA); PG8_STAGE(PG8_SA(0, 1), cA + hstep, voffA);
         if (wr == 1) PG8_BAR;
         PG8_WAIT_V(2); PG8_BAR;
-        PG8_STAGE(PG8_SB(1, 0), cB + kstep, voffB); PG8_STAGE(PG8_SA(1, 0), cA + kstep, voffA); PG8_STAGE(PG8_SB(1, 1), cB + hstep + kstep, voffB);
+        PG8_STAGE(PG8_SB(1, 0), cB + kstep, voffB); PG8_STAGE(PG8_SA(1, 0), cA + kstep, voffA); PG8_STAGE(PG8_SB(1, 1), cB + hstepB + kstep, voffB);
         PG8_WAIT_V(6); PG8_BAR;
     } else {
-        PG8_STAGE(PG8_SB(0, 0), cB, voffB); PG8_STAGE(PG8_SA(0, 0), cA, voffA); PG8_STAGE(PG8_SB(0, 1), cB + hstep, voffB); PG8_STAGE(PG8_SA(0, 1), cA + hstep, voffA);
+        PG8_STAGE(PG8_SB(0, 0), cB, voffB); PG8_STAGE(PG8_SA(0, 0), cA, voffA); PG8_STAGE(PG8_SB(0, 1), cB + hstepB, voffB); PG8_STAGE(PG8_SA(0, 1), cA + hstep, voffA);
         if (wr == 1) PG8_BAR;
         PG8_WAIT_V(4); PG8_BAR;
-        PG8_STAGE(PG8_SB(1, 0), cB + kstep, voffB); PG8_STAGE(PG8_SA(1, 0), cA + kstep, voffA); PG8_STAGE(PG8_SB(1, 1), cB + hstep + kstep, voffB);
+        PG8_STAGE(PG8_SB(1, 0), cB + kstep, voffB); PG8_STAGE(PG8_SA(1, 0), cA + kstep, voffA); PG8_STAGE(PG8_SB(1, 1), cB + hstepB + kstep, voffB);
         PG8_WAIT_V(6); PG8_BAR;
     }
     for (;;) {
@@ -211,11 +212,11 @@
             if constexpr (SP2) {
             PG8_LDB(B0, 0, 0); PG8_LDB(B1, 0, 1); PG8_SCHED; PG8_LDA(At, 0, 0); PG8_STAGE(PG8_SA(1, 1), a1 + hstep, voffA);
             PG8_WAIT_V(8); PG8_WAIT_L(0); PG8_BAR; PG8_MMA(0, 0, At, B0); PG8_MMA(0, 1, At, B1); PG8_BAR; PG8_SCHED;
-            PG8_LDA(At, 0, 1); PG8_STAGE(PG8_SB(0, 0), b2, voffB); PG8_STAGE(PG8_SB(0, 1), b2 + hstep, voffB); PG8_STAGE(PG8_SA(0, 0), a2, voffA);
+            PG8_LDA(At, 0, 1); PG8_STAGE(PG8_SB(0, 0), b2, voffB); PG8_STAGE(PG8_SB(0, 1), b2 + hstepB, voffB); PG8_STAGE(PG8_SA(0, 0), a2, voffA);
             PG8_WAIT_V(8); PG8_WAIT_L(0); PG8_BAR; PG8_MMA(1, 0, At, B0); PG8_MMA(1, 1, At, B1); PG8_BAR; PG8_SCHED;
             PG8_LDB(B0, 1, 0); PG8_LDB(B1, 1, 1); PG8_SCHED; PG8_LDA(At, 1, 0); PG8_STAGE(PG8_SA(0, 1), a2 + hstep, voffA);
             PG8_WAIT_V(8); PG8_WAIT_L(0); PG8_BAR; PG8_MMA(0, 0, At, B0); PG8_MMA(0, 1, At, B1); PG8_BAR; PG8_SCHED;
-            PG8_LDA(At, 1, 1); PG8_STAGE(PG8_SB(1, 0), b3, voffB); PG8_STAGE(PG8_SB(1, 1), b3 + hstep, voffB); PG8_STAGE(PG8_SA(1, 0), a3, voffA);
+            PG8_LDA(At, 1, 1); PG8_STAGE(PG8_SB(1, 0), b3, voffB); PG8_STAGE(PG8_SB(1, 1), b3 + hstepB, voffB); PG8_STAGE(PG8_SA(1, 0), a3, voffA);
             PG8_WAIT_V(8); PG8_WAIT_L(0); PG8_BAR; PG8_MMA(1, 0, At, B0); PG8_MMA(1, 1, At, B1); PG8_BAR; PG8_SCHED;
             } else {
             PG8_LDB(B0, 0, 0); PG8_SCHED; PG8_LDA(At, 0, 0); PG8_STAGE(PG8_SA(1, 1), a1 + hstep, voffA);
@@ -224,7 +225,7 @@
             PG8_BAR; PG8_WAIT_L(0); PG8_MMA(0, 1, At, B1); PG8_BAR;
             PG8_LDA(At, 0, 1); PG8_STAGE(PG8_SA(0, 0), a2, voffA);
             PG8_BAR; PG8_WAIT_L(0); PG8_MMA(1, 0, At, B0); PG8_BAR; PG8_SCHED;
-            PG8_STAGE(PG8_SB(0, 1), b2 + hstep, voffB);
+            PG8_STAGE(PG8_SB(0, 1), b2 + hstepB, voffB);
             PG8_WAIT_V(6); PG8_BAR; PG8_MMA(1, 1, At, B1); PG8_BAR;
             PG8_LDB(B0, 1, 0); PG8_SCHED; PG8_LDA(At, 1, 0); PG8_STAGE(PG8_SA(0, 1), a2 + hstep, voffA);
             PG8_WAIT_L(8); PG8_BAR; PG8_WAIT_L(0); PG8_MMA(0, 0, At, B0); PG8_BAR; PG8_SCHED;
@@ -232,7 +233,7 @@
             PG8_BAR; PG8_WAIT_L(0); PG8_MMA(0, 1, At, B1); PG8_BAR;
             PG8_LDA(At, 1, 1); PG8_STAGE(PG8_SA(1, 0), a3, voffA);
             PG8_BAR; PG8_WAIT_L(0); PG8_MMA(1, 0, At, B0); PG8_BAR; PG8_SCHED;
-            PG8_STAGE(PG8_SB(1, 1), b3 + hstep, voffB);
+            PG8_STAGE(PG8_SB(1, 1), b3 + hstepB, voffB);
             PG8_WAIT_V(6); PG8_BAR; PG8_MMA(1, 1, At, B1); PG8_BAR;
             }
         }
@@ -272,12 +273,12 @@
 constexpr size_t MiB = 1u << 20;
 constexpr size_t WS_WIN = 1 * MiB, WS_WOUT = 23 * MiB, WS_WUP = 31 * MiB, WS_WDN = 75 * MiB;
 constexpr size_t WS_PART = 97 * MiB;
-constexpr size_t WS_XB = 98 * MiB + 4096;
+constexpr size_t WS_BAR = 98 * MiB;
+constexpr size_t WS_XB = 98 * MiB + 16384 + 4096;
 constexpr size_t WS_P = 131 * MiB;
 constexpr size_t WS_Y = 219 * MiB;
-constexpr size_t WS_GU = 131 * MiB;
-constexpr size_t WS_A = 219 * MiB;
-constexpr size_t WS_END = 307 * MiB;
+constexpr size_t WS_A = 131 * MiB;
+constexpr size_t WS_END = 251 * MiB;
 constexpr int LDS_BYTES = 147456;
 #define LAS __attribute__((address_space(3)))
 typedef unsigned short bf16;
@@ -304,7 +305,7 @@
     const int nblk = N / 32, kb = item / nblk, nb = item % nblk, k0 = 64 * kb, n0 = 32 * nb;
     float wv[32];
 #pragma unroll
-    for (int i = 0; i < 32; ++i) { const int kk = 2 * i + (lane >> 5); wv[i] = ((const __attribute__((address_space(1))) float*)W)[(size_t)(k0 + kk) * N + n0 + (lane & 31)]; }
+    for (int i = 0; i < 32; ++i) { const int kk = 2 * i + (lane >> 5); wv[i] = __builtin_nontemporal_load(((const __attribute__((address_space(1))) float*)W) + (size_t)(k0 + kk) * N + n0 + (lane & 31)); }
 #pragma unroll
     for (int i = 0; i < 32; ++i) { const int kk = 2 * i + (lane >> 5); const float g = gain ? ((const __attribute__((address_space(1))) float*)gain)[k0 + kk] : 1.0f; scr[kk * 33 + (lane & 31)] = wv[i] * g; }
     LDS_WAIT(); asm volatile("" ::: "memory");
@@ -315,7 +316,7 @@
 #pragma unroll
     for (int j = 0; j < 4; ++j) { const int n = (lane >> 3) + 8 * j; const LAS float* s = scr + (8 * c) * 33 + n;
         v4u o; o.x = pk2(s[0 * 33] * cs, s[1 * 33] * cs); o.y = pk2(s[2 * 33] * cs, s[3 * 33] * cs); o.z = pk2(s[4 * 33] * cs, s[5 * 33] * cs); o.w = pk2(s[6 * 33] * cs, s[7 * 33] * cs);
-        *(__attribute__((address_space(1))) v4u*)(WT + (size_t)(rb + n) * K + k0 + 8 * c) = o; }
+        __builtin_nontemporal_store(o, (__attribute__((address_space(1))) v4u*)(WT + (size_t)(rb + n) * K + k0 + 8 * c)); }
     LDS_WAIT(); asm volatile("" ::: "memory");
 }
 
@@ -412,6 +413,11 @@
         *(__attribute__((address_space(1))) v2u*)(Y + (size_t)(t0 + r) * DM + coff + lane * 4) = o; }
 }
 
+typedef short v4i16_t __attribute__((ext_vector_type(4)));
+__device__ __forceinline__ bf16x8 vtfrag(const LAS bf16* p) {
+    const v4i16_t lo = __builtin_amdgcn_ds_read_tr16_b64_v4i16((LAS v4i16_t*)p), hi = __builtin_amdgcn_ds_read_tr16_b64_v4i16((LAS v4i16_t*)(p + 4 * 96));
+    return (bf16x8){lo[0], lo[1], lo[2], lo[3], hi[0], hi[1], hi[2], hi[3]};
+}
 __device__ __forceinline__ void mixer_unit(LAS unsigned char* lds, int unit, const bf16* P, bf16* Y, const float* conv_w, const float* sgu_norm, const float* sgu_w, const float* sgu_b, int tid, int wave, int lane) {
     const int t0 = unit * 64;
     asm volatile("" : "+v"(tid), "+v"(lane));
@@ -421,13 +427,8 @@
     {
         const int hd = wave, r = lane & 31, h = lane >> 5;
         const int pr = (r & 0x13) | ((r & 4) << 1) | ((r & 8) >> 1);
-        LAS bf16* Vt = (LAS bf16*)(lds + wave * 5120);
-        bf16x8 atri[2];
-#pragma unroll
-        for (int sI = 0; sI < 2; ++sI) { v4u t;
-            t.x = ((16 * sI + 8 * h + 0 > pr) ? 0x3F80u : 0u) | ((16 * sI + 8 * h + 1 > pr) ? 0x3F800000u : 0u); t.y = ((16 * sI + 8 * h + 2 > pr) ? 0x3F80u : 0u) | ((16 * sI + 8 * h + 3 > pr) ? 0x3F800000u : 0u);
-            t.z = ((16 * sI + 8 * h + 4 > pr) ? 0x3F80u : 0u) | ((16 * sI + 8 * h + 5 > pr) ? 0x3F800000u : 0u); t.w = ((16 * sI + 8 * h + 6 > pr) ? 0x3F80u : 0u) | ((16 * sI + 8 * h + 7 > pr) ? 0x3F800000u : 0u);
-            atri[sI] = __builtin_bit_cast(bf16x8, t); }
+        LAS bf16* Vr = (LAS bf16*)(lds + wave * 6144);
+        const LAS bf16* vtb = Vr + (8 * h + ((lane & 15) >> 2)) * 96 + 16 * ((lane >> 4) & 1) + 4 * (lane & 3);
         f32x16 oacc[2][2];
         bf16x8 kfn[4]; v4u vvn[4];
         { const bf16* kp = P + (size_t)(t0 + 32 + pr) * NIN + 1792 + hd * 64 + 8 * h;
@@ -435,40 +436,39 @@
           for (int ks = 0; ks < 4; ++ks) kfn[ks] = *(const __attribute__((address_space(1))) bf16x8*)(kp + 16 * ks);
 #pragma unroll
           for (int i = 0; i < 4; ++i) vvn[i] = *(const __attribute__((address_space(1))) v4u*)(P + (size_t)(t0 + 32 + (lane >> 3) + 8 * i) * NIN + 2304 + hd * 64 + 8 * (lane & 7)); }
-        LAS bf16x8* Qs = (LAS bf16x8*)(lds + 40960 + wave * 8192);
+        bf16x8 kf2[4]; v4u vv2[4];
+        { const bf16* kp = P + (size_t)(t0 + pr) * NIN + 1792 + hd * 64 + 8 * h;
+#pragma unroll
+          for (int ks = 0; ks < 4; ++ks) kf2[ks] = *(const __attribute__((address_space(1))) bf16x8*)(kp + 16 * ks);
+#pragma unroll
+          for (int i = 0; i < 4; ++i) vv2[i] = *(const __attribute__((address_space(1))) v4u*)(P + (size_t)(t0 + (lane >> 3) + 8 * i) * NIN + 2304 + hd * 64 + 8 * (lane & 7)); }
+        LAS bf16x8* Qs = (LAS bf16x8*)(lds + 49152 + wave * 8192);
 #pragma unroll
         for (int ks = 0; ks < 4; ++ks) { Qs[ks * 64 + lane] = *(const __attribute__((address_space(1))) bf16x8*)(P + (size_t)(t0 + r) * NIN + 1280 + hd * 64 + 16 * ks + 8 * h); Qs[(4 + ks) * 64 + lane] = *(const __attribute__((address_space(1))) bf16x8*)(P + (size_t)(t0 + 32 + r) * NIN + 1280 + hd * 64 + 16 * ks + 8 * h); }
 #pragma unroll
         for (int a = 0; a < 2; ++a)
 #pragma unroll
             for (int b = 0; b < 2; ++b) oacc[a][b] = (f32x16){};
-        float lsA = 0.f, lsB = 0.f; bool actA = true, actB = true;
-#define SB_CHAIN(Z, O0, O1, LS, DIAGV) do { \
-            f32x16 cin; float Lv[16]; \
-            _Pragma("unroll") for (int jj = 0; jj < 16; ++jj) { const float zz = Z[jj]; const float ex = __builtin_amdgcn_exp2f(-fabsf(zz)); const float lsig = fminf(zz, 0.f) - __builtin_amdgcn_logf(1.0f + ex); \
-                Lv[jj] = lsig - zz; cin[jj] = lsig + LS; } \
-            if (DIAGV) { _Pragma("unroll") for (int jj = 0; jj < 16; ++jj) { const int keyl = 16 * (jj >> 3) + 8 * h + (jj & 7); Lv[jj] = (keyl < r) ? Lv[jj] : 0.f; } } \
-            float rowsum = 0.f; unsigned lh[8], ll[8]; \
-            _Pragma("unroll") for (int j = 0; j < 16; j += 2) { rowsum += Lv[j] + Lv[j + 1]; \
-                const unsigned hp = pk2(Lv[j], Lv[j + 1]); lh[j >> 1] = hp; ll[j >> 1] = pk2(Lv[j] - bflo(hp), Lv[j + 1] - bfhi(hp)); } \
-            const bf16x8 bh0 = __builtin_bit_cast(bf16x8, (v4u){lh[0], lh[1], lh[2], lh[3]}), bh1 = __builtin_bit_cast(bf16x8, (v4u){lh[4], lh[5], lh[6], lh[7]}); \
-            const bf16x8 bl0 = __builtin_bit_cast(bf16x8, (v4u){ll[0], ll[1], ll[2], ll[3]}), bl1 = __builtin_bit_cast(bf16x8, (v4u){ll[4], ll[5], ll[6], ll[7]}); \
-            f32x16 lw = __builtin_amdgcn_mfma_f32_32x32x16_bf16(atri[0], bh0, cin, 0, 0, 0); \
-            lw = __builtin_amdgcn_mfma_f32_32x32x16_bf16(atri[1], bh1, lw, 0, 0, 0); \
-            lw = __builtin_amdgcn_mfma_f32_32x32x16_bf16(atri[0], bl0, lw, 0, 0, 0); \
-            lw = __builtin_amdgcn_mfma_f32_32x32x16_bf16(atri[1], bl1, lw, 0, 0, 0); \
-            float wv[16]; \
-            _Pragma("unroll") for (int jj = 0; jj < 16; ++jj) wv[jj] = __builtin_amdgcn_exp2f(lw[jj]); \
-            if (DIAGV) { _Pragma("unroll") for (int jj = 0; jj < 16; ++jj) { const int keyl = 16 * (jj >> 3) + 8 * h + (jj & 7); wv[jj] = (keyl < r) ? wv[jj] : 0.f; } } \
+        float lsA = 1.0f, lsB = 1.0f; bool actA = true, actB = true;
+#define SB_CHAIN(Z, O0, O1, SURV, DIAGV) do { \
+            float om[16], be[16]; \
+            _Pragma("unroll") for (int jj = 0; jj < 16; ++jj) { const float zz = Z[jj]; const float ex = __builtin_amdgcn_exp2f(-fabsf(zz)); const float rr = __builtin_amdgcn_rcpf(1.0f + ex); const float er = ex * rr; \
+                be[jj] = zz >= 0.f ? rr : er; om[jj] = zz >= 0.f ? er : rr; } \
+            if (DIAGV) { _Pragma("unroll") for (int jj = 0; jj < 16; ++jj) { const int keyl = 16 * (jj >> 3) + 8 * h + (jj & 7); const bool valid = keyl < r; om[jj] = valid ? om[jj] : 1.0f; be[jj] = valid ? be[jj] : 0.f; } } \
+            float sl[8], sh[8]; sl[7] = 1.0f; sh[7] = 1.0f; \
+            _Pragma("unroll") for (int i = 6; i >= 0; --i) { sl[i] = sl[i + 1] * om[i + 1]; sh[i] = sh[i + 1] * om[8 + i + 1]; } \
+            const float pl = sl[0] * om[0], ph = sh[0] * om[8]; \
+            const float plx = __shfl_xor(pl, 32), phx = __shfl_xor(ph, 32); \
+            const float hh = ph * phx; \
+            const float sc_hi = SURV * (h ? 1.0f : phx), sc_lo = SURV * (hh * (h ? 1.0f : plx)); \
             unsigned wp[8]; \
-            _Pragma("unroll") for (int j = 0; j < 16; j += 2) wp[j >> 1] = pk2(wv[j], wv[j + 1]); \
+            _Pragma("unroll") for (int i = 0; i < 8; i += 2) { wp[i >> 1] = pk2(be[i] * sl[i] * sc_lo, be[i + 1] * sl[i + 1] * sc_lo); wp[4 + (i >> 1)] = pk2(be[8 + i] * sh[i] * sc_hi, be[9 + i] * sh[i + 1] * sc_hi); } \
+            SURV *= (pl * plx) * hh; \
             const bf16x8 w0 = __builtin_bit_cast(bf16x8, (v4u){wp[0], wp[1], wp[2], wp[3]}), w1 = __builtin_bit_cast(bf16x8, (v4u){wp[4], wp[5], wp[6], wp[7]}); \
-            const LAS bf16* vr = Vt + r * 40 + 8 * h; \
-            O0 = __builtin_amdgcn_mfma_f32_32x32x16_bf16(*(const LAS bf16x8*)(vr), w0, O0, 0, 0, 0); \
-            O0 = __builtin_amdgcn_mfma_f32_32x32x16_bf16(*(const LAS bf16x8*)(vr + 16), w1, O0, 0, 0, 0); \
-            O1 = __builtin_amdgcn_mfma_f32_32x32x16_bf16(*(const LAS bf16x8*)(vr + 32 * 40), w0, O1, 0, 0, 0); \
-            O1 = __builtin_amdgcn_mfma_f32_32x32x16_bf16(*(const LAS bf16x8*)(vr + 32 * 40 + 16), w1, O1, 0, 0, 0); \
-            LS += rowsum + __shfl_xor(rowsum, 32); } while (0)
+            O0 = __builtin_amdgcn_mfma_f32_32x32x16_bf16(vtfrag(vtb), w0, O0, 0, 0, 0); \
+            O0 = __builtin_amdgcn_mfma_f32_32x32x16_bf16(vtfrag(vtb + 16 * 96), w1, O0, 0, 0, 0); \
+            O1 = __builtin_amdgcn_mfma_f32_32x32x16_bf16(vtfrag(vtb + 32), w0, O1, 0, 0, 0); \
+            O1 = __builtin_amdgcn_mfma_f32_32x32x16_bf16(vtfrag(vtb + 16 * 96 + 32), w1, O1, 0, 0, 0); } while (0)
         for (int k0 = t0 + 32;; k0 -= 32) {
             const bool doA = actA && (k0 <= t0);
             f32x16 zB = {}, zA = {};
@@ -479,19 +479,20 @@
 #pragma unroll
                 for (int ks = 0; ks < 4; ++ks) zA = __builtin_amdgcn_mfma_f32_32x32x16_bf16(kfn[ks], Qs[ks * 64 + lane], zA, 0, 0, 0); }
 #pragma unroll
-            for (int i = 0; i < 4; ++i) { const int key = (lane >> 3) + 8 * i, c = lane & 7; const v4u vv = vvn[i];
-                LAS bf16* vd = Vt + (8 * c) * 40 + key;
-                vd[0] = (bf16)(vv.x & 0xffffu); vd[40] = (bf16)(vv.x >> 16); vd[80] = (bf16)(vv.y & 0xffffu); vd[120] = (bf16)(vv.y >> 16);
-                vd[160] = (bf16)(vv.z & 0xffffu); vd[200] = (bf16)(vv.z >> 16); vd[240] = (bf16)(vv.w & 0xffffu); vd[280] = (bf16)(vv.w >> 16); }
-            if (k0 >= 32) { const bf16* kp = P + (size_t)(k0 - 32 + pr) * NIN + 1792 + hd * 64 + 8 * h;
-#pragma unroll
-                for (int ks = 0; ks < 4; ++ks) kfn[ks] = *(const __attribute__((address_space(1))) bf16x8*)(kp + 16 * ks);
-#pragma unroll
-                for (int i = 0; i < 4; ++i) vvn[i] = *(const __attribute__((address_space(1))) v4u*)(P + (size_t)(k0 - 32 + (lane >> 3) + 8 * i) * NIN + 2304 + hd * 64 + 8 * (lane & 7)); }
+            for (int i = 0; i < 4; ++i) { const int key = (lane >> 3) + 8 * i, c = lane & 7; *(LAS v4u*)(Vr + key * 96 + 8 * c) = vvn[i]; }
+#pragma unroll
+            for (int ks = 0; ks < 4; ++ks) kfn[ks] = kf2[ks];
+#pragma unroll
+            for (int i = 0; i < 4; ++i) vvn[i] = vv2[i];
+            if (k0 >= 64) { const bf16* kp = P + (size_t)(k0 - 64 + pr) * NIN + 1792 + hd * 64 + 8 * h;
+#pragma unroll
+                for (int ks = 0; ks < 4; ++ks) kf2[ks] = *(const __attribute__((address_space(1))) bf16x8*)(kp + 16 * ks);
+#pragma unroll
+                for (int i = 0; i < 4; ++i) vv2[i] = *(const __attribute__((address_space(1))) v4u*)(P + (size_t)(k0 - 64 + (lane >> 3) + 8 * i) * NIN + 2304 + hd * 64 + 8 * (lane & 7)); }
             if (actB) { const bool dg = (k0 == t0 + 32); SB_CHAIN(zB, oacc[1][0], oacc[1][1], lsB, dg);
-                if (__builtin_amdgcn_ballot_w64(lsB > -150.1f) == 0ull) actB = false; }
+                if (__builtin_amdgcn_ballot_w64(lsB > 1e-37f) == 0ull) actB = false; }
             if (doA) { const bool dg = (k0 == t0); SB_CHAIN(zA, oacc[0][0], oacc[0][1], lsA, dg);
-                if (__builtin_amdgcn_ballot_w64(lsA > -150.1f) == 0ull) actA = false; }
+                if (__builtin_amdgcn_ballot_w64(lsA > 1e-37f) == 0ull) actA = false; }
             if (k0 < 32 || !(actA || actB)) break;
         }
 #undef SB_CHAIN
@@ -507,12 +508,15 @@
             const f32x4 sa = *(const LAS f32x4*)(sm_ss + (32 * qh + r) * 8), sb = *(const LAS f32x4*)(sm_ss + (32 * qh + r) * 8 + 4);
             const float tot = ((sa[0] + sa[1]) + (sa[2] + sa[3])) + ((sb[0] + sb[1]) + (sb[2] + sb[3]));
             const float rs = __builtin_amdgcn_rsqf(tot * (1.0f / 512.0f) + EPS);
-            bf16* yp = Y + (size_t)(t0 + 32 * qh + r) * DM + 512 + hd * 64 + 4 * h;
+            bf16* yp = Y + (size_t)(t0 + 32 * qh + r) * DM + 512 + hd * 64 + 8 * h;
 #pragma unroll
             for (int db = 0; db < 2; ++db)
 #pragma unroll
-                for (int g4 = 0; g4 < 4; ++g4) { const f32x16& o = oacc[qh][db]; v2u w; w.x = pk2(o[4 * g4 + 0] * rs, o[4 * g4 + 1] * rs); w.y = pk2(o[4 * g4 + 2] * rs, o[4 * g4 + 3] * rs);
-                    *(__attribute__((address_space(1))) v2u*)(yp + 32 * db + 8 * g4) = w; }
+                for (int kk = 0; kk < 2; ++kk) { const f32x16& o = oacc[qh][db]; const int ga = 8 * kk, gb2 = 8 * kk + 4;
+                    const unsigned ax = pk2(o[ga + 0] * rs, o[ga + 1] * rs), ay = pk2(o[ga + 2] * rs, o[ga + 3] * rs), bx_ = pk2(o[gb2 + 0] * rs, o[gb2 + 1] * rs), by_ = pk2(o[gb2 + 2] * rs, o[gb2 + 3] * rs);
+                    auto sx = __builtin_amdgcn_permlane32_swap(ax, bx_, false, false), sy = __builtin_amdgcn_permlane32_swap(ay, by_, false, false);
+                    v4u w; w.x = sx[0]; w.y = sy[0]; w.z = sx[1]; w.w = sy[1];
+                    *(__attribute__((address_space(1))) v4u*)(yp + 32 * db + 16 * kk) = w; }
         }
     }
     const int c8 = (tid & 31) * 8, rg = tid >> 5, tb = t0 + 4 * rg;
@@ -558,7 +562,8 @@
         const float v0 = bflo(u.x), v1 = bfhi(u.x), v2 = bflo(u.y), v3 = bfhi(u.y);
         const float ss = wave_sum((v0 * v0 + v1 * v1) + (v2 * v2 + v3 * v3)); const float rs = __builtin_amdgcn_rsqf(ss * (1.0f / 256.0f) + EPS);
         const unsigned a = pk2(v0 * rs * g[0], v1 * rs * g[1]), b = pk2(v2 * rs * g[2], v3 * rs * g[3]);
-        vnT[(lane * 4 + 0) * 136 + s] = (bf16)(a & 0xffffu); vnT[(lane * 4 + 1) * 136 + s] = (bf16)(a >> 16); vnT[(lane * 4 + 2) * 136 + s] = (bf16)(b & 0xffffu); vnT[(lane * 4 + 3) * 136 + s] = (bf16)(b >> 16); } } }
+        const int sx = s ^ (((lane >> 1) & 7) << 3);
+        vnT[(lane * 4 + 0) * 136 + sx] = (bf16)(a & 0xffffu); vnT[(lane * 4 + 1) * 136 + sx] = (bf16)(a >> 16); vnT[(lane * 4 + 2) * 136 + sx] = (bf16)(b & 0xffffu); vnT[(lane * 4 + 3) * 136 + sx] = (bf16)(b >> 16); } } }
     float ug0[16], ug1[16], bbv[16];
 #pragma unroll
     for (int j = 0; j < 16; ++j) { const int rl = 32 * rh + (j & 3) + 8 * (j >> 2) + 4 * hi; const bf16* up = P + (size_t)(t0 + rl) * NIN + 768 + h * 64;
@@ -573,7 +578,8 @@
             for (int i = 0; i < 8; ++i) wv[i] = (s0 + i <= tcl) ? wv[i] : 0.f;
             v4u ap; ap.x = pk2(wv[0], wv[1]); ap.y = pk2(wv[2], wv[3]); ap.z = pk2(wv[4], wv[5]); ap.w = pk2(wv[6], wv[7]);
             const bf16x8 af = __builtin_bit_cast(bf16x8, ap);
-            const bf16x8 b0 = *(const LAS bf16x8*)(vnT + (h * 64 + r32) * 136 + s0), b1 = *(const LAS bf16x8*)(vnT + (h * 64 + 32 + r32) * 136 + s0);
+            const int sw = s0 ^ (((r32 >> 3) & 3) << 3);
+            const bf16x8 b0 = *(const LAS bf16x8*)(vnT + (h * 64 + r32) * 136 + sw), b1 = *(const LAS bf16x8*)(vnT + (h * 64 + 32 + r32) * 136 + (sw ^ 32));
             o0 = __builtin_amdgcn_mfma_f32_32x32x16_bf16(af, b0, o0, 0, 0, 0);
             o1 = __builtin_amdgcn_mfma_f32_32x32x16_bf16(af, b1, o1, 0, 0, 0); }
 #pragma unroll
@@ -586,33 +592,6 @@
     LDS_WAIT(); __syncthreads();
 }
 
-__device__ __forceinline__ void ffn_gate_phase(const bf16* GU, bf16* A, const float* fconv, int hf, int gtid, int gthreads) {
-    for (int it = gtid; it < 256 * 176; it += gthreads) { const int rb = it / 176, cgp = it % 176, pnl = cgp >> 4, cc = (cgp & 15) * 8, ch = 1408 * hf + 128 * pnl + cc;
-        float wg[3][8], wu[3][8];
-#pragma unroll
-        for (int i = 0; i < 3; ++i) { const f32x4 a0 = *(const __attribute__((address_space(1))) f32x4*)(fconv + (size_t)i * NUP + ch), a1 = *(const __attribute__((address_space(1))) f32x4*)(fconv + (size_t)i * NUP + ch + 4), b0 = *(const __attribute__((address_space(1))) f32x4*)(fconv + (size_t)i * NUP + DFF + ch), b1 = *(const __attribute__((address_space(1))) f32x4*)(fconv + (size_t)i * NUP + DFF + ch + 4);
-#pragma unroll
-            for (int e = 0; e < 4; ++e) { wg[i][e] = a0[e]; wg[i][4 + e] = a1[e]; wu[i][e] = b0[e]; wu[i][4 + e] = b1[e]; } }
-        float g2[8], g1[8], u2[8], u1[8];
-#pragma unroll
-        for (int e = 0; e < 8; ++e) { g2[e] = g1[e] = u2[e] = u1[e] = 0.f; }
-        for (int r = -2; r < 64; ++r) { const int t = 64 * rb + r; float g0[8], u0[8];
-            if (t >= 0) { const v4u gv = *(const __attribute__((address_space(1))) v4u*)(GU + (size_t)t * NIN + 256 * pnl + cc), uv = *(const __attribute__((address_space(1))) v4u*)(GU + (size_t)t * NIN + 256 * pnl + 128 + cc);
-                g0[0] = bflo(gv.x); g0[1] = bfhi(gv.x); g0[2] = bflo(gv.y); g0[3] = bfhi(gv.y); g0[4] = bflo(gv.z); g0[5] = bfhi(gv.z); g0[6] = bflo(gv.w); g0[7] = bfhi(gv.w);
-                u0[0] = bflo(uv.x); u0[1] = bfhi(uv.x); u0[2] = bflo(uv.y); u0[3] = bfhi(uv.y); u0[4] = bflo(uv.z); u0[5] = bfhi(uv.z); u0[6] = bflo(uv.w); u0[7] = bfhi(uv.w); }
-            else {
-#pragma unroll
-                for (int e = 0; e < 8; ++e) { g0[e] = 0.f; u0[e] = 0.f; } }
-            if (r >= 0) { float o[8];
-#pragma unroll
-                for (int e = 0; e < 8; ++e) { const float G = wg[0][e] * g2[e] + wg[1][e] * g1[e] + wg[2][e] * g0[e], U = wu[0][e] * u2[e] + wu[1][e] * u1[e] + wu[2][e] * u0[e];
-                    o[e] = G * __builtin_amdgcn_rcpf(1.0f + __expf(-G)) * U; }
-                v4u ov; ov.x = pk2(o[0], o[1]); ov.y = pk2(o[2], o[3]); ov.z = pk2(o[4], o[5]); ov.w = pk2(o[6], o[7]);
-                *(__attribute__((address_space(1))) v4u*)(A + (size_t)t * DFF + ch) = ov; }
-#pragma unroll
-            for (int e = 0; e < 8; ++e) { g2[e] = g1[e]; g1[e] = g0[e]; u2[e] = u1[e]; u1[e] = u0[e]; } }
-    }
-}
 __global__ void __launch_bounds__(NTHR, 2) hybrid_fwd(Args args) {
     extern __shared__ __attribute__((aligned(16))) unsigned char lds_raw[];
     LAS unsigned char* lds = (LAS unsigned char*)lds_raw;
@@ -626,7 +605,7 @@
 #undef PUTP
     }
     __syncthreads();
-    XcdBarrier xbar = xcd_barrier_post((unsigned*)args.ws, MISC);
+    XcdBarrier xbar = xcd_barrier_post((unsigned*)(args.ws + WS_BAR), MISC);
     const int tid = threadIdx.x, lane = tid & 63, wave = __builtin_amdgcn_readfirstlane(tid >> 6);
     const int G = gridDim.x, bx = blockIdx.x;
     const int gw = bx * NWAVES + wave, NGW = G * NWAVES;
@@ -648,7 +627,7 @@
             int gw_ = gw, lane_ = lane; asm volatile("" : "+s"(gw_), "+v"(lane_));
             for (int m = gw_; m < S; m += NGW) { const __attribute__((address_space(1))) f32x4* xr = (const __attribute__((address_space(1))) f32x4*)(x_in + (size_t)m * DM) + lane_; f32x4 v[4]; float ss = 0.f;
 #pragma unroll
-                for (int j = 0; j < 4; ++j) { v[j] = xr[64 * j]; ss += (v[j][0] * v[j][0] + v[j][1] * v[j][1]) + (v[j][2] * v[j][2] + v[j][3] * v[j][3]); }
+                for (int j = 0; j < 4; ++j) { v[j] = __builtin_nontemporal_load(xr + 64 * j); ss += (v[j][0] * v[j][0] + v[j][1] * v[j][1]) + (v[j][2] * v[j][2] + v[j][3] * v[j][3]); }
                 ss = wave_sum(ss);
                 __attribute__((address_space(1))) v2u* o8 = (__attribute__((address_space(1))) v2u*)(XB + (size_t)m * DM) + lane_;
 #pragma unroll
@@ -683,7 +662,8 @@
             if (!some_idle || bx >= first_idle) { const int nw = (some_idle ? G - first_idle : G) * NWAVES, iw = (some_idle ? bx - first_idle : bx) * NWAVES + wave;
                 PHASE_PTRS(); LAS float* scr = (LAS float*)(lds + wave * 16384); int lane_ = lane; asm volatile("" : "+v"(lane_));
                 MAKE_CS(); for (int it = iw; it < cvt_n; it += nw) cvt_layer_item(cs, cvt_layer, cvt_first + it, scr, lane_); } }
-        if (step < 0) grid.sync(); else xcd_barrier(xbar);
+        if (ws == nullptr) grid.sync();
+        xcd_barrier(xbar);
     }
     { const float* nfin = INP(13); const bf16* XBf = (const bf16*)(ws + WS_XB);
       for (int m = gw; m < S; m += NGW) { const __attribute__((address_space(1))) v2u* xr = (const __attribute__((address_space(1))) v2u*)(XBf + (size_t)m * DM) + lane; f32x4 v[4]; float ss = 0.f;
@@ -692,24 +672,21 @@
         const float rs = __builtin_amdgcn_rsqf(wave_sum(ss) * (1.0f / 1024.0f) + EPS);
         __attribute__((address_space(1))) f32x4* orow = (__attribute__((address_space(1))) f32x4*)(xo + (size_t)m * DM) + lane;
 #pragma unroll
-        for (int j = 0; j < 4; ++j) { const f32x4 g = *((const __attribute__((address_space(1))) f32x4*)nfin + lane + 64 * j); orow[64 * j] = v[j] * rs * g; } } }
+        for (int j = 0; j < 4; ++j) { const f32x4 g = *((const __attribute__((address_space(1))) f32x4*)nfin + lane + 64 * j); __builtin_nontemporal_store(v[j] * rs * g, orow + 64 * j); } } }
 }
 
 extern "C" void kernel_launch(void* const* d_in, const int* in_sizes, int n_in, void* d_out, int out_size, void* d_ws, size_t ws_size, hipStream_t stream) {
     static int grid = 0;
     if (grid == 0) {
         if (n_in != 14 || out_size != S * DM || ws_size < WS_END) { fprintf(stderr, "kernel_launch: unexpected shapes / workspace (%d inputs, out %d, ws %zu)\n", n_in, out_size, ws_size); grid = -1; return; }
-        int dev = 0, cus = 0, per_cu = 0;
+        int dev = 0, cus = 0;
         hipGetDevice(&dev); hipDeviceGetAttribute(&cus, hipDeviceAttributeMultiprocessorCount, dev);
         hipFuncSetAttribute((const void*)hybrid_fwd, hipFuncAttributeMaxDynamicSharedMemorySize, LDS_BYTES);
-        hipOccupancyMaxActiveBlocksPerMultiprocessor(&per_cu, (const void*)hybrid_fwd, NTHR, LDS_BYTES);
         (void)hipGetLastError();
-        if (per_cu < 1) per_cu = 1;
         grid = cus * 1;
     }
     if (grid < 0) return;
-    hipMemsetAsync((unsigned char*)d_ws, 0, 16384, stream);
-    hipMemsetAsync((unsigned char*)d_ws + WS_XB - 4096, 0, 4096, stream);
+    hipMemsetAsync((unsigned char*)d_ws + WS_BAR, 0, 16384 + 4096, stream);
     Args a{};
     for (int i = 0; i < 14; ++i) a.in[i] = (const float*)d_in[i];
     a.out = (float*)d_out; a.ws = (unsigned char*)d_ws;
```

New measurement: 1.820 ms. -6.9%, faster.
